# Kernel tuning notes

Measured on AMD Instinct MI355X. Metric: run time of the kernel, lower is better.

The kernel has to match this reference:

```python
"""One inference step (DEPTH layers) of a hybrid chunk-causal streaming encoder.

Each layer is a single mixer sub-layer with two parallel head groups:
  h -> pre-RMSNorm -> ONE combined input projection whose columns are split into
  group A (W_A = 512, 8 heads): gated DeltaNet. Short causal depthwise conv (width 4) + SiLU on
          q/k/v, L2-normed q/k, per-head data-dependent decay g = -exp(A_log) * softplus(a + dt_bias),
          beta = sigmoid(b), delta-rule state S_t = a_t S_{t-1} + k_t beta_t (v_t - a_t S_{t-1}^T k_t)^T,
          o_t = S_t^T q_t (computed in 64-frame blocks, exact per-token recurrence),
          per-head RMSNorm of o times SiLU gate path z_A;
  group B (W_B = 512, 8 heads): chunk-band softmax attention. Frames grouped in chunks of 64;
          each frame reads its own chunk and the previous 8 chunks (576-key band gathered per chunk),
          QK-norm (per-head RMSNorm of q and k), learned per-head bias indexed by clipped
          relative distance, output times SiLU gate path z_B;
  concat(A, B) -> ONE output projection -> residual add;
  then per-layer input embedding: e = RMSNorm(p[i] @ W_ple), h = h + sigmoid(h @ W_gate) * e.

Inputs:
  x_prompt  (BATCH, SEQ, D_MODEL)           first SEQ frames of BATCH new streams (positions 0..SEQ-1)
  x_sample  (DEC_BATCH, DEC_SEQ, D_MODEL)   next frames of DEC_BATCH running streams (positions PAST_LEN..)
  state_conv (DEPTH, DEC_BATCH, CONV_W-1, QKV_A)        last raw q/k/v rows of group A
  state_gdn  (DEPTH, DEC_BATCH, H_A, DK, DV)            gated-delta state matrices
  cache_k, cache_v (DEPTH, DEC_BATCH, min(BAND_PAST, PAST_LEN), H_B, D_B)  newest band K/V rows
  p_prompt (DEPTH, BATCH, SEQ, PLE_DIM), p_sample (DEPTH, DEC_BATCH, DEC_SEQ, PLE_DIM)
  followed by the per-layer weights (leading DEPTH axis).
Returns the tuple
  (y_prompt (BATCH, SEQ, D_MODEL), y_sample (DEC_BATCH, DEC_SEQ, D_MODEL),
   conv_prompt (DEPTH, BATCH, CONV_W-1, QKV_A), gdn_prompt (DEPTH, BATCH, H_A, DK, DV),
   k_prompt, v_prompt (DEPTH, BATCH, min(BAND_PAST, SEQ), H_B, D_B),
   conv_sample (DEPTH, DEC_BATCH, CONV_W-1, QKV_A), gdn_sample (DEPTH, DEC_BATCH, H_A, DK, DV),
   k_sample, v_sample (DEPTH, DEC_BATCH, DEC_SEQ, H_B, D_B))
"""
import math
import jax
import jax.numpy as jnp
from jax import lax
import numpy as np

D_MODEL = 1024
BATCH = 8
SEQ = 8192
DEPTH = 1
DEC_BATCH = 16
DEC_SEQ = 16
PAST_LEN = 2048

CHUNK = 64
PLE_DIM = 256
H_A = 8
DK = 64
DV = 64
W_A = H_A * DV
QKV_A = 2 * H_A * DK + H_A * DV
CONV_W = 4
H_B = 8
D_B = 64
W_B = H_B * D_B
LEFT_CHUNKS = 8
BAND_PAST = LEFT_CHUNKS * CHUNK
MAX_REL = 128
N_REL = 2 * MAX_REL + 1
D_MIX = W_A + W_B
SPLIT_SIZES = (QKV_A, H_A, H_A, W_A, W_B, W_B, W_B, W_B)
D_PROJ = sum(SPLIT_SIZES)
EPS = 1e-6


def rms_norm(x, g):
    xf = x.astype(jnp.float32)
    y = xf * lax.rsqrt(jnp.mean(xf * xf, axis=-1, keepdims=True) + EPS)
    return (y * g.astype(jnp.float32)).astype(x.dtype)


def l2_norm(x):
    xf = x.astype(jnp.float32)
    return (xf * lax.rsqrt(jnp.sum(xf * xf, axis=-1, keepdims=True) + EPS)).astype(x.dtype)


def _gated_delta_blocked(q, k, v, g, beta, s0):
    '''Gated delta rule, exact per-token recurrence evaluated in blocks of min(CHUNK, T).
    q, k: (B,T,H,DK); v: (B,T,H,DV); g (log decay), beta: (B,T,H); s0: (B,H,DK,DV).
    Returns o (B,T,H,DV) and final state (B,H,DK,DV).'''
    b, t, h, _ = q.shape
    dv = v.shape[-1]
    out_dtype, st_dtype = v.dtype, s0.dtype
    blen = min(CHUNK, t)
    n = t // blen
    f32 = jnp.float32

    def blk(a):
        return a.astype(f32).reshape(b, n, blen, h, -1).transpose(0, 3, 1, 2, 4)

    q, k, v = blk(q), blk(k), blk(v)
    g = g.astype(f32).reshape(b, n, blen, h).transpose(0, 3, 1, 2)
    beta = beta.astype(f32).reshape(b, n, blen, h).transpose(0, 3, 1, 2)
    gc = jnp.cumsum(g, axis=-1)
    incl = jnp.tril(jnp.ones((blen, blen), bool))
    strict = jnp.tril(jnp.ones((blen, blen), bool), -1)
    decay = jnp.exp(jnp.where(incl, gc[..., :, None] - gc[..., None, :], -jnp.inf))
    kk = jnp.einsum('bhnid,bhnjd->bhnij', k, k)
    lower = jnp.where(strict, beta[..., :, None] * kk * decay, 0.0) + jnp.eye(blen, dtype=f32)
    rhs = jnp.concatenate([v * beta[..., None], k * (beta * jnp.exp(gc))[..., None]], axis=-1)
    sol = lax.linalg.triangular_solve(lower, rhs, left_side=True, lower=True)
    u, w = sol[..., :dv], sol[..., dv:]
    qk = jnp.einsum('bhnid,bhnjd->bhnij', q, k) * decay
    q_dec = q * jnp.exp(gc)[..., None]
    k_tail = k * jnp.exp(gc[..., -1:] - gc)[..., None]
    g_tot = jnp.exp(gc[..., -1])

    def step(s, xs):
        u_c, w_c, qk_c, qd_c, kt_c, gt_c = xs
        v_new = u_c - jnp.einsum('bhld,bhde->bhle', w_c, s)
        o_c = jnp.einsum('bhld,bhde->bhle', qd_c, s) + jnp.einsum('bhij,bhje->bhie', qk_c, v_new)
        s = s * gt_c[..., None, None] + jnp.einsum('bhld,bhle->bhde', kt_c, v_new)
        return s, o_c

    xs = tuple(jnp.moveaxis(a, 2, 0) for a in (u, w, qk, q_dec, k_tail, g_tot))
    s_fin, o = lax.scan(step, s0.astype(f32), xs)
    o = o.transpose(1, 0, 3, 2, 4).reshape(b, t, h, dv)
    return o.astype(out_dtype), s_fin.astype(st_dtype)


def _rel_bias(table, qpos, kpos):
    rel = jnp.clip(qpos[:, None] - kpos[None, :], -MAX_REL, MAX_REL) + MAX_REL
    return table[:, rel].astype(jnp.float32)


def _softmax_attend(q, k, v, bias, valid=None):
    s = jnp.einsum('bqhd,bkhd->bhqk', q, k).astype(jnp.float32) * (D_B ** -0.5) + bias
    if valid is not None:
        s = jnp.where(valid, s, -jnp.inf)
    p = jax.nn.softmax(s, axis=-1)
    return jnp.einsum('bhqk,bkhd->bqhd', p.astype(v.dtype), v)


def _band_attention_prompt(q, k, v, table):
    '''Each 64-frame chunk attends to its own chunk and the 8 previous chunks. q,k,v: (B,T,H,D).'''
    b, t, h, d = q.shape
    n = t // CHUNK
    span = BAND_PAST + CHUNK
    kpad = jnp.pad(k, ((0, 0), (BAND_PAST, 0), (0, 0), (0, 0)))
    vpad = jnp.pad(v, ((0, 0), (BAND_PAST, 0), (0, 0), (0, 0)))
    bias = _rel_bias(table, BAND_PAST + jnp.arange(CHUNK), jnp.arange(span))
    qc = jnp.moveaxis(q.reshape(b, n, CHUNK, h, d), 1, 0)

    def one(args):
        c, qb = args
        start = c * CHUNK
        kb = lax.dynamic_slice_in_dim(kpad, start, span, axis=1)
        vb = lax.dynamic_slice_in_dim(vpad, start, span, axis=1)
        valid = (start + jnp.arange(span)) >= BAND_PAST
        return _softmax_attend(qb, kb, vb, bias, valid)

    o = lax.map(one, (jnp.arange(n), qc))
    return jnp.moveaxis(o, 0, 1).reshape(b, t, h, d)


def _band_attention_sample(q, k_new, v_new, k_cache, v_cache, table):
    '''New frames start a new chunk: they read the cached band rows and all new rows.'''
    wc = k_cache.shape[1]
    tn = q.shape[1]
    kb = jnp.concatenate([k_cache, k_new], axis=1)
    vb = jnp.concatenate([v_cache, v_new], axis=1)
    bias = _rel_bias(table, wc + jnp.arange(tn), jnp.arange(wc + tn))
    return _softmax_attend(q, kb, vb, bias)


def _layer(h, p_i, conv0, s0, k_cache, v_cache, ln_g, w_in, conv_w, a_log, dt_bias,
           gdn_norm_g, q_norm_g, k_norm_g, rel_bias, w_out, w_ple_proj, ple_norm_g, w_ple_gate):
    b, t, _ = h.shape
    xn = rms_norm(h, ln_g)
    proj = xn @ w_in
    split_at = np.cumsum(SPLIT_SIZES)[:-1].tolist()
    qkv_a, a_raw, b_raw, z_a, q_b, k_b, v_b, z_b = jnp.split(proj, split_at, axis=-1)

    xcat = jnp.concatenate([conv0, qkv_a], axis=1)
    conv = sum(xcat[:, j:j + t] * conv_w[j] for j in range(CONV_W))
    new_conv = xcat[:, xcat.shape[1] - (CONV_W - 1):]
    conv = jax.nn.silu(conv)
    q_a, k_a, v_a = jnp.split(conv, [H_A * DK, 2 * H_A * DK], axis=-1)
    q_a = l2_norm(q_a.reshape(b, t, H_A, DK)) * (DK ** -0.5)
    k_a = l2_norm(k_a.reshape(b, t, H_A, DK))
    v_a = v_a.reshape(b, t, H_A, DV)
    beta = jax.nn.sigmoid(b_raw.astype(jnp.float32))
    g = -jnp.exp(a_log.astype(jnp.float32)) * jax.nn.softplus(
        a_raw.astype(jnp.float32) + dt_bias.astype(jnp.float32))
    o_a, s_new = _gated_delta_blocked(q_a, k_a, v_a, g, beta, s0)
    o_a = rms_norm(o_a, gdn_norm_g).reshape(b, t, W_A) * jax.nn.silu(z_a)

    q_b = rms_norm(q_b.reshape(b, t, H_B, D_B), q_norm_g)
    k_b = rms_norm(k_b.reshape(b, t, H_B, D_B), k_norm_g)
    v_b = v_b.reshape(b, t, H_B, D_B)
    if k_cache is None:
        o_b = _band_attention_prompt(q_b, k_b, v_b, rel_bias)
        keep = min(BAND_PAST, t)
        k_state, v_state = k_b[:, t - keep:], v_b[:, t - keep:]
    else:
        o_b = _band_attention_sample(q_b, k_b, v_b, k_cache, v_cache, rel_bias)
        k_state, v_state = k_b, v_b
    o_b = o_b.reshape(b, t, W_B) * jax.nn.silu(z_b)

    h = h + jnp.concatenate([o_a, o_b], axis=-1) @ w_out
    e = rms_norm(p_i @ w_ple_proj, ple_norm_g)
    h = h + jax.nn.sigmoid(h @ w_ple_gate) * e
    return h, new_conv, s_new, k_state, v_state


def setup_inputs(seed: int = 0) -> dict:
    key = jax.random.key(seed)
    ks = jax.random.split(key, 24)
    f32 = jnp.float32

    def nrm(k, shape, s):
        return jax.random.normal(k, shape, f32) * s

    wc = min(BAND_PAST, PAST_LEN)
    dt = jnp.exp(jax.random.uniform(ks[12], (DEPTH, H_A), f32, math.log(1e-3), math.log(1e-1)))
    return {
        'x_prompt': nrm(ks[0], (BATCH, SEQ, D_MODEL), 1.0),
        'x_sample': nrm(ks[1], (DEC_BATCH, DEC_SEQ, D_MODEL), 1.0),
        'state_conv': nrm(ks[2], (DEPTH, DEC_BATCH, CONV_W - 1, QKV_A), 1.0),
        'state_gdn': nrm(ks[3], (DEPTH, DEC_BATCH, H_A, DK, DV), 0.3),
        'cache_k': nrm(ks[4], (DEPTH, DEC_BATCH, wc, H_B, D_B), 1.0),
        'cache_v': nrm(ks[5], (DEPTH, DEC_BATCH, wc, H_B, D_B), 1.0),
        'p_prompt': nrm(ks[6], (DEPTH, BATCH, SEQ, PLE_DIM), 1.0),
        'p_sample': nrm(ks[7], (DEPTH, DEC_BATCH, DEC_SEQ, PLE_DIM), 1.0),
        'ln_g': 1.0 + nrm(ks[8], (DEPTH, D_MODEL), 0.05),
        'w_in': nrm(ks[9], (DEPTH, D_MODEL, D_PROJ), D_MODEL ** -0.5),
        'conv_w': nrm(ks[10], (DEPTH, CONV_W, QKV_A), CONV_W ** -0.5),
        'a_log': jnp.log(jax.random.uniform(ks[11], (DEPTH, H_A), f32, 1.0, 16.0)),
        'dt_bias': dt + jnp.log(-jnp.expm1(-dt)),
        'gdn_norm_g': 1.0 + nrm(ks[13], (DEPTH, DV), 0.05),
        'q_norm_g': 1.0 + nrm(ks[14], (DEPTH, D_B), 0.05),
        'k_norm_g': 1.0 + nrm(ks[15], (DEPTH, D_B), 0.05),
        'rel_bias': nrm(ks[16], (DEPTH, H_B, N_REL), 0.5),
        'w_out': nrm(ks[17], (DEPTH, D_MIX, D_MODEL), D_MIX ** -0.5),
        'w_ple_proj': nrm(ks[18], (DEPTH, PLE_DIM, D_MODEL), PLE_DIM ** -0.5),
        'ple_norm_g': 1.0 + nrm(ks[19], (DEPTH, D_MODEL), 0.05),
        'w_ple_gate': nrm(ks[20], (DEPTH, D_MODEL, D_MODEL), D_MODEL ** -0.5),
    }


def reference(x_prompt, x_sample, state_conv, state_gdn, cache_k, cache_v, p_prompt, p_sample,
              ln_g, w_in, conv_w, a_log, dt_bias, gdn_norm_g, q_norm_g, k_norm_g, rel_bias,
              w_out, w_ple_proj, ple_norm_g, w_ple_gate):
    hp, hs = x_prompt, x_sample
    bp = x_prompt.shape[0]
    conv_p, gdn_p, kp, vp = [], [], [], []
    conv_s, gdn_s, ksm, vsm = [], [], [], []
    for i in range(DEPTH):
        w_i = (ln_g[i], w_in[i], conv_w[i], a_log[i], dt_bias[i], gdn_norm_g[i], q_norm_g[i],
               k_norm_g[i], rel_bias[i], w_out[i], w_ple_proj[i], ple_norm_g[i], w_ple_gate[i])
        conv0 = jnp.zeros((bp, CONV_W - 1, QKV_A), x_prompt.dtype)
        s0 = jnp.zeros((bp, H_A, DK, DV), x_prompt.dtype)
        hp, c_p, g_p, k_p, v_p = _layer(hp, p_prompt[i], conv0, s0, None, None, *w_i)
        hs, c_s, g_s, k_s, v_s = _layer(hs, p_sample[i], state_conv[i], state_gdn[i],
                                        cache_k[i], cache_v[i], *w_i)
        conv_p.append(c_p); gdn_p.append(g_p); kp.append(k_p); vp.append(v_p)
        conv_s.append(c_s); gdn_s.append(g_s); ksm.append(k_s); vsm.append(v_s)
    conv_prompt = jnp.stack(conv_p)
    gdn_prompt = jnp.stack(gdn_p)
    k_prompt = jnp.stack(kp)
    v_prompt = jnp.stack(vp)
    conv_sample = jnp.stack(conv_s)
    gdn_sample = jnp.stack(gdn_s)
    k_sample = jnp.stack(ksm)
    v_sample = jnp.stack(vsm)
    return (hp, hs, conv_prompt, gdn_prompt, k_prompt, v_prompt,
            conv_sample, gdn_sample, k_sample, v_sample)
```

## Files before the change

### kernel.hip

```cpp
#include <hip/hip_runtime.h>
#include <cstdio>
#include <cstdint>
#ifndef MK_N_LAUNCHES
#define MK_N_LAUNCHES 1
#endif
namespace pg8 {
#define PG8_LAS __attribute__((address_space(3)))
typedef unsigned short bf16_t;
typedef short bf16x8 __attribute__((ext_vector_type(8)));
typedef float f32x4 __attribute__((ext_vector_type(4)));
typedef unsigned u32x4 __attribute__((ext_vector_type(4)));
constexpr int BM = 256, BK = 64, HALF = 128, HTB = HALF * BK * 2  , STAGE_BYTES = 8 * HTB, NXCD = 8, WGM = 8;

__host__ __device__ __forceinline__ int lds_byte(int r, int c) { const int st = (r >> 4) * 2 + (c >> 5), rr = r & 15, cc = c & 31, ob = rr * 64 + cc * 2; return st * 1024 + (ob ^ (((ob >> 9) & 1) << 5)); }
__host__ __device__ __forceinline__ void stage_rc(int b, int& R, int& C) { const int st = b / 1024, sb = b % 1024, swz = sb ^ (((sb >> 9) & 1) << 5); R = (st >> 1) * 16 + swz / 64; C = (st & 1) * 32 + (swz % 64) / 2; }
__host__ __device__ __forceinline__ int perm32(int rho) { const int n = rho >> 4, i = rho & 15; return 8 * (i >> 2) + 4 * n + (i & 3); }

struct Unit { int pm, pn; };
struct Gemm { const bf16_t* A; const bf16_t* Bt; int M, N, K; };

struct StaticOrder {
    int nM, nN, nwg, G, c;
    __host__ __device__ void init(int M, int N, int G_, int c_) { nM = M / BM; nN = N / BM; nwg = nM * nN; G = G_; c = c_; }
    __host__ __device__ bool next(int i, Unit& u) const {
        const long L = (long)i * G + c; if (L >= nwg) return false;
        int wgid = (int)L; { const int q = nwg / NXCD, r = nwg % NXCD, xcd = wgid % NXCD, off = wgid / NXCD; wgid = (xcd < r ? xcd * (q + 1) : r * (q + 1) + (xcd - r) * q) + off; }
        const int nig = WGM * nN, gid = wgid / nig, fm = gid * WGM, gsz = (nM - fm) < WGM ? (nM - fm) : WGM;
        u.pm = fm + ((wgid % nig) % gsz); u.pn = (wgid % nig) / gsz; return true;
    }
    __device__ __forceinline__ void a_ready(const Unit&) const {}
    __device__ __forceinline__ void done(const Unit&) const {}
};

typedef float f32x2c __attribute__((ext_vector_type(2))); typedef __bf16 bf16x2c __attribute__((ext_vector_type(2)));
__device__ __forceinline__ unsigned cvt_pk_bf16_v(float lo, float hi) { const f32x2c v = {lo, hi}; const bf16x2c b = __builtin_convertvector(v, bf16x2c); return __builtin_bit_cast(unsigned, b); }
__device__ __forceinline__ unsigned cvt_pk_bf16(float lo, float hi) { unsigned r; asm volatile("v_cvt_pk_bf16_f32 %0, %1, %2" : "=v"(r) : "v"(lo), "v"(hi)); return r; }
typedef unsigned u32x2 __attribute__((ext_vector_type(2)));
struct EpiProj {
    static constexpr bool PERM = true, AFTER_DRAIN = false;
    bf16_t* qkva; bf16_t* qkvb; bf16_t* z;
    __device__ __forceinline__ void operator()(const f32x4 (&acc)[2][2][4][2], const Unit& u_, int wr, int wc, int fr, int fq) const {
        Unit u = u_; asm volatile("" : "+s"(u.pm), "+s"(u.pn));
        bf16_t* base; int ldc, colt;
        if (u.pn < 6) { base = qkva; ldc = 1536; colt = u.pn * 256; }
        else if (u.pn < 12) { base = qkvb; ldc = 1536; colt = (u.pn - 6) * 256; }
        else { base = z; ldc = 1024; colt = (u.pn - 12) * 256; }
        const int row0 = u.pm * BM + wr * 64 + fr; const int col0 = colt + wc * 32 + 8 * fq;
#pragma unroll
        for (int ai = 0; ai < 2; ++ai)
#pragma unroll
            for (int m = 0; m < 4; ++m) { bf16_t* rowp = base + (size_t)(row0 + ai * HALF + m * 16) * ldc + col0;
#pragma unroll
                for (int bj = 0; bj < 2; ++bj) { const f32x4 v0 = acc[ai][bj][m][0], v1 = acc[ai][bj][m][1];
                    u32x4 w; w.x = cvt_pk_bf16(v0[0], v0[1]); w.y = cvt_pk_bf16(v0[2], v0[3]); w.z = cvt_pk_bf16(v1[0], v1[1]); w.w = cvt_pk_bf16(v1[2], v1[3]);
                    *(u32x4*)(rowp + bj * HALF) = w; } }
    }
};
struct EpiE {
    static constexpr bool PERM = true, AFTER_DRAIN = false;
    bf16_t* E; float* ssq;
    __device__ __forceinline__ void operator()(const f32x4 (&acc)[2][2][4][2], const Unit& u_, int wr, int wc, int fr, int fq) const {
        Unit u = u_; asm volatile("" : "+s"(u.pm), "+s"(u.pn));
        const int row0 = u.pm * BM + wr * 64 + fr; const int col0 = u.pn * BM + wc * 32 + 8 * fq;
#pragma unroll
        for (int ai = 0; ai < 2; ++ai)
#pragma unroll
            for (int m = 0; m < 4; ++m) { const int row = row0 + ai * HALF + m * 16; bf16_t* rowp = E + (size_t)row * 1024 + col0; float s = 0.f;
#pragma unroll
                for (int bj = 0; bj < 2; ++bj) { const f32x4 v0 = acc[ai][bj][m][0], v1 = acc[ai][bj][m][1];
                    s += (v0[0] * v0[0] + v0[1] * v0[1]) + (v0[2] * v0[2] + v0[3] * v0[3]) + (v1[0] * v1[0] + v1[1] * v1[1]) + (v1[2] * v1[2] + v1[3] * v1[3]);
                    u32x4 w; w.x = cvt_pk_bf16(v0[0], v0[1]); w.y = cvt_pk_bf16(v0[2], v0[3]); w.z = cvt_pk_bf16(v1[0], v1[1]); w.w = cvt_pk_bf16(v1[2], v1[3]);
                    *(u32x4*)(rowp + bj * HALF) = w; }
                s += __shfl_xor(s, 16); s += __shfl_xor(s, 32);
                if (fq == 0) atomicAdd(ssq + row, s);
                asm volatile("" ::: "memory"); }
    }
};
struct EpiOut {
    static constexpr bool PERM = false, AFTER_DRAIN = false;
    const float* xp; const float* xs; float* y; bf16_t* h1b;
    __device__ __forceinline__ void operator()(const f32x4 (&acc)[2][2][4][2], const Unit& u_, int wr, int wc, int fr, int fq) const {
        Unit u = u_; asm volatile("" : "+s"(u.pm), "+s"(u.pn));
        const int col0 = u.pn * BM + wc * 32 + 4 * fq;
#pragma unroll
        for (int ai = 0; ai < 2; ++ai)
#pragma unroll
            for (int m = 0; m < 4; ++m) { const int row = u.pm * BM + ai * HALF + wr * 64 + m * 16 + fr;
                const float* xrow = (u.pm < 256) ? xp + (size_t)row * 1024 : xs + (size_t)(row - 65536) * 1024;
#pragma unroll
                for (int bj = 0; bj < 2; ++bj)
#pragma unroll
                    for (int n = 0; n < 2; ++n) { const int col = col0 + bj * HALF + n * 16;
                        const f32x4 h = *(const f32x4*)(xrow + col) + acc[ai][bj][m][n];
                        *(f32x4*)(y + (size_t)row * 1024 + col) = h;
                        u32x2 w; w.x = cvt_pk_bf16(h[0], h[1]); w.y = cvt_pk_bf16(h[2], h[3]); *(u32x2*)(h1b + (size_t)row * 1024 + col) = w; }
                if (m & 1) asm volatile("" ::: "memory"); }
    }
};
struct EpiGate {
    static constexpr bool PERM = false, AFTER_DRAIN = false;
    float* y; const bf16_t* E; const float* ssq; const float* pg;
    __device__ __forceinline__ void operator()(const f32x4 (&acc)[2][2][4][2], const Unit& u_, int wr, int wc, int fr, int fq) const {
        Unit u = u_; asm volatile("" : "+s"(u.pm), "+s"(u.pn));
        const int col0 = u.pn * BM + wc * 32 + 4 * fq;
        f32x4 g4[2][2];
#pragma unroll
        for (int bj = 0; bj < 2; ++bj)
#pragma unroll
            for (int n = 0; n < 2; ++n) g4[bj][n] = *(const f32x4*)(pg + col0 + bj * HALF + n * 16);
#pragma unroll
        for (int ai = 0; ai < 2; ++ai)
#pragma unroll
            for (int m = 0; m < 4; ++m) { const int row = u.pm * BM + ai * HALF + wr * 64 + m * 16 + fr;
                const float rstd = __builtin_amdgcn_rsqf(ssq[row] * (1.0f / 1024.0f) + 1e-6f);
#pragma unroll
                for (int bj = 0; bj < 2; ++bj)
#pragma unroll
                    for (int n = 0; n < 2; ++n) { const int col = col0 + bj * HALF + n * 16; const size_t off = (size_t)row * 1024 + col;
                        const f32x4 h = *(const f32x4*)(y + off); const u32x2 eb = *(const u32x2*)(E + off); const f32x4 a = acc[ai][bj][m][n];
                        f32x4 e; e[0] = __uint_as_float(eb.x << 16); e[1] = __uint_as_float(eb.x & 0xffff0000u); e[2] = __uint_as_float(eb.y << 16); e[3] = __uint_as_float(eb.y & 0xffff0000u);
                        f32x4 o;
#pragma unroll
                        for (int i = 0; i < 4; ++i) { const float sg = __builtin_amdgcn_rcpf(1.0f + __expf(-a[i])); o[i] = h[i] + sg * (e[i] * rstd * g4[bj][n][i]); }
                        *(f32x4*)(y + off) = o; }
                if (m & 1) asm volatile("" ::: "memory"); }
    }
};
struct PanelOrder { int pm, n;
    __device__ __forceinline__ bool next(int i, Unit& u) const { if (i >= n) return false; u.pm = pm; u.pn = i; return true; }
    __device__ __forceinline__ void a_ready(const Unit&) const {}
    __device__ __forceinline__ void done(const Unit&) const {} };
struct EpiOutB {
    static constexpr bool PERM = true, AFTER_DRAIN = false;
    const float* xp; bf16_t* h1b;
    __device__ __forceinline__ void operator()(const f32x4 (&acc)[2][2][4][2], const Unit& u_, int wr, int wc, int fr, int fq) const {
        Unit u = u_; asm volatile("" : "+s"(u.pm), "+s"(u.pn));
        const int row0 = u.pm * BM + wr * 64 + fr; const int col0 = u.pn * BM + wc * 32 + 8 * fq;
#pragma unroll
        for (int ai = 0; ai < 2; ++ai)
#pragma unroll
            for (int m = 0; m < 4; ++m) { const size_t off = (size_t)(row0 + ai * HALF + m * 16) * 1024 + col0;
#pragma unroll
                for (int bj = 0; bj < 2; ++bj) { const f32x4 x0 = *(const f32x4*)(xp + off + bj * HALF), x1 = *(const f32x4*)(xp + off + bj * HALF + 4);
                    const f32x4 v0 = acc[ai][bj][m][0] + x0, v1 = acc[ai][bj][m][1] + x1;
                    u32x4 w; w.x = cvt_pk_bf16(v0[0], v0[1]); w.y = cvt_pk_bf16(v0[2], v0[3]); w.z = cvt_pk_bf16(v1[0], v1[1]); w.w = cvt_pk_bf16(v1[2], v1[3]);
                    *(u32x4*)(h1b + off + bj * HALF) = w; }
                if (m & 1) asm volatile("" ::: "memory"); }
    }
};
struct EpiGateB {
    static constexpr bool PERM = true, AFTER_DRAIN = false;
    float* y; const bf16_t* h1b; const bf16_t* E; const float* ssq; const float* pg;
    __device__ __forceinline__ void operator()(const f32x4 (&acc)[2][2][4][2], const Unit& u_, int wr, int wc, int fr, int fq) const {
        Unit u = u_; asm volatile("" : "+s"(u.pm), "+s"(u.pn));
        const int row0 = u.pm * BM + wr * 64 + fr; const int col0 = u.pn * BM + wc * 32 + 8 * fq;
        f32x4 g4[2][2];
#pragma unroll
        for (int bj = 0; bj < 2; ++bj)
#pragma unroll
            for (int n = 0; n < 2; ++n) g4[bj][n] = *(const f32x4*)(pg + col0 + bj * HALF + 4 * n);
#pragma unroll
        for (int ai = 0; ai < 2; ++ai)
#pragma unroll
            for (int m = 0; m < 4; ++m) { const int row = row0 + ai * HALF + m * 16; const size_t off = (size_t)row * 1024 + col0;
                const float rstd = __builtin_amdgcn_rsqf(ssq[row] * (1.0f / 1024.0f) + 1e-6f);
#pragma unroll
                for (int bj = 0; bj < 2; ++bj) { const u32x4 hb = *(const u32x4*)(h1b + off + bj * HALF), eb = *(const u32x4*)(E + off + bj * HALF);
                    const unsigned hw[4] = {hb.x, hb.y, hb.z, hb.w}, ew[4] = {eb.x, eb.y, eb.z, eb.w};
                    f32x4 o[2];
#pragma unroll
                    for (int i = 0; i < 8; ++i) { const float h = (i & 1) ? __uint_as_float(hw[i >> 1] & 0xffff0000u) : __uint_as_float(hw[i >> 1] << 16);
                        const float ee = (i & 1) ? __uint_as_float(ew[i >> 1] & 0xffff0000u) : __uint_as_float(ew[i >> 1] << 16);
                        const float a = acc[ai][bj][m][i >> 2][i & 3]; const float sg = __builtin_amdgcn_rcpf(1.0f + __expf(-a));
                        o[i >> 2][i & 3] = h + sg * (ee * rstd * g4[bj][i >> 2][i & 3]); }
                    *(f32x4*)(y + off + bj * HALF) = o[0]; *(f32x4*)(y + off + bj * HALF + 4) = o[1]; }
                if (m & 1) asm volatile("" ::: "memory"); }
    }
};
template <class Epi, class Sched, bool ALIGN_EPI = false, bool SP2 = false>
__device__ __forceinline__ void gemm_phase(PG8_LAS unsigned char* lds, const Gemm g, const Sched& S, const Epi& E) {
    int tid_l = threadIdx.x; asm volatile("" : "+v"(tid_l));
    const int tid = tid_l, wid = __builtin_amdgcn_readfirstlane(tid >> 6), lane = tid & 63, wr = wid >> 2, wc = wid & 3, fr = lane & 15, fq = lane >> 4;
    const int K = g.K, nt = K / BK;
    unsigned voffA[2], voffB[2];
#pragma unroll
    for (int i = 0; i < 2; ++i) { int R, C; stage_rc(tid * 16 + i * 8192, R, C); const int Rb = Epi::PERM ? ((R & ~31) + perm32(R & 31)) : R;
        voffA[i] = (unsigned)(R * K + C) * 2u; voffB[i] = (unsigned)(Rb * K + C) * 2u; }
    const size_t kstep = (size_t)(BK * 2);
    const size_t hstep = (size_t)HALF * K * 2;
    const size_t tstep = 2 * hstep;
    const unsigned ldsw = (unsigned)wid * 1024u;
    const int aoff = lds_byte(wr * 64 + fr, fq * 8), boff = lds_byte(wc * 32 + fr, fq * 8);
#define PG8_SA(b, h) (((b) * 2 + (h)) * HTB)
#define PG8_SB(b, h) ((4 + (b) * 2 + (h)) * HTB)
#define PG8_STAGE(bufoff, gbase, voff) do { _Pragma("unroll") for (int _i = 0; _i < 2; ++_i) \
        __builtin_amdgcn_global_load_lds((const unsigned*)((const char*)(gbase) + (voff)[_i]), (PG8_LAS unsigned*)(lds + (bufoff) + ldsw + _i * 8192), 16, 0, 0); } while (0)
#define PG8_LDA(dst, b, h) do { _Pragma("unroll") for (int m = 0; m < 4; ++m) _Pragma("unroll") for (int k = 0; k < 2; ++k) dst[m][k] = *(const PG8_LAS bf16x8*)(lds + PG8_SA(b, h) + aoff + m * 2048 + k * 1024); } while (0)
#define PG8_LDB(dst, b, h) do { _Pragma("unroll") for (int n = 0; n < 2; ++n) _Pragma("unroll") for (int k = 0; k < 2; ++k) dst[n][k] = *(const PG8_LAS bf16x8*)(lds + PG8_SB(b, h) + boff + n * 2048 + k * 1024); } while (0)
#define PG8_MMA(ai, bj, At, Bt) do { __builtin_amdgcn_s_setprio(1); _Pragma("unroll") for (int m = 0; m < 4; ++m) _Pragma("unroll") for (int n = 0; n < 2; ++n) _Pragma("unroll") for (int k = 0; k < 2; ++k) \
        acc[ai][bj][m][n] = __builtin_amdgcn_mfma_f32_16x16x32_bf16(Bt[n][k], At[m][k], acc[ai][bj][m][n], 0, 0, 0); __builtin_amdgcn_s_setprio(0); } while (0)
#define PG8_WAIT_V(n) asm volatile("s_waitcnt vmcnt(" #n ")" ::: "memory")
#define PG8_WAIT_L(n) asm volatile("s_waitcnt lgkmcnt(" #n ")" ::: "memory")
#define PG8_BAR __builtin_amdgcn_s_barrier()
#define PG8_SCHED __builtin_amdgcn_sched_barrier(0)
    Unit cur, nxt; int ui = 0;
    if (!S.next(0, cur)) return;
    f32x4 acc[2][2][4][2];
#pragma unroll
    for (int a = 0; a < 2; ++a)
#pragma unroll
        for (int b = 0; b < 2; ++b)
#pragma unroll
            for (int m = 0; m < 4; ++m)
#pragma unroll
                for (int n = 0; n < 2; ++n) acc[a][b][m][n] = (f32x4){0.f, 0.f, 0.f, 0.f};
    bf16x8 At[4][2], B0[2][2], B1[2][2];
    const char* cA = (const char*)g.A + (size_t)cur.pm * tstep; const char* cB = (const char*)g.Bt + (size_t)cur.pn * tstep;
    S.a_ready(cur);
    if constexpr (SP2) {
        PG8_STAGE(PG8_SB(0, 0), cB, voffB); PG8_STAGE(PG8_SB(0, 1), cB + hstep, voffB); PG8_STAGE(PG8_SA(0, 0), cA, voffA); PG8_STAGE(PG8_SA(0, 1), cA + hstep, voffA);
        if (wr == 1) PG8_BAR;
        PG8_WAIT_V(2); PG8_BAR;
        PG8_STAGE(PG8_SB(1, 0), cB + kstep, voffB); PG8_STAGE(PG8_SA(1, 0), cA + kstep, voffA); PG8_STAGE(PG8_SB(1, 1), cB + hstep + kstep, voffB);
        PG8_WAIT_V(6); PG8_BAR;
    } else {
        PG8_STAGE(PG8_SB(0, 0), cB, voffB); PG8_STAGE(PG8_SA(0, 0), cA, voffA); PG8_STAGE(PG8_SB(0, 1), cB + hstep, voffB); PG8_STAGE(PG8_SA(0, 1), cA + hstep, voffA);
        if (wr == 1) PG8_BAR;
        PG8_WAIT_V(4); PG8_BAR;
        PG8_STAGE(PG8_SB(1, 0), cB + kstep, voffB); PG8_STAGE(PG8_SA(1, 0), cA + kstep, voffA); PG8_STAGE(PG8_SB(1, 1), cB + hstep + kstep, voffB);
        PG8_WAIT_V(6); PG8_BAR;
    }
    for (;;) {
        const bool has_next = S.next(ui + 1, nxt);
        const char* nA = has_next ? (const char*)g.A + (size_t)nxt.pm * tstep : cA; const char* nB = has_next ? (const char*)g.Bt + (size_t)nxt.pn * tstep : cB;
        for (int t = 0; t < nt; t += 2) {
            const bool last = (t == nt - 2);
            const char* a1 = cA + (size_t)(t + 1) * kstep;
            const char* a2 = last ? nA : cA + (size_t)(t + 2) * kstep; const char* b2 = last ? nB : cB + (size_t)(t + 2) * kstep;
            const char* a3 = a2 + kstep; const char* b3 = b2 + kstep;
            if (last && has_next) S.a_ready(nxt);
            if constexpr (SP2) {
            PG8_LDB(B0, 0, 0); PG8_LDB(B1, 0, 1); PG8_SCHED; PG8_LDA(At, 0, 0); PG8_STAGE(PG8_SA(1, 1), a1 + hstep, voffA);
            PG8_WAIT_V(8); PG8_WAIT_L(0); PG8_BAR; PG8_MMA(0, 0, At, B0); PG8_MMA(0, 1, At, B1); PG8_BAR; PG8_SCHED;
            PG8_LDA(At, 0, 1); PG8_STAGE(PG8_SB(0, 0), b2, voffB); PG8_STAGE(PG8_SB(0, 1), b2 + hstep, voffB); PG8_STAGE(PG8_SA(0, 0), a2, voffA);
            PG8_WAIT_V(8); PG8_WAIT_L(0); PG8_BAR; PG8_MMA(1, 0, At, B0); PG8_MMA(1, 1, At, B1); PG8_BAR; PG8_SCHED;
            PG8_LDB(B0, 1, 0); PG8_LDB(B1, 1, 1); PG8_SCHED; PG8_LDA(At, 1, 0); PG8_STAGE(PG8_SA(0, 1), a2 + hstep, voffA);
            PG8_WAIT_V(8); PG8_WAIT_L(0); PG8_BAR; PG8_MMA(0, 0, At, B0); PG8_MMA(0, 1, At, B1); PG8_BAR; PG8_SCHED;
            PG8_LDA(At, 1, 1); PG8_STAGE(PG8_SB(1, 0), b3, voffB); PG8_STAGE(PG8_SB(1, 1), b3 + hstep, voffB); PG8_STAGE(PG8_SA(1, 0), a3, voffA);
            PG8_WAIT_V(8); PG8_WAIT_L(0); PG8_BAR; PG8_MMA(1, 0, At, B0); PG8_MMA(1, 1, At, B1); PG8_BAR; PG8_SCHED;
            } else {
            PG8_LDB(B0, 0, 0); PG8_SCHED; PG8_LDA(At, 0, 0); PG8_STAGE(PG8_SA(1, 1), a1 + hstep, voffA);
            PG8_WAIT_L(8); PG8_BAR; PG8_WAIT_L(0); PG8_MMA(0, 0, At, B0); PG8_BAR; PG8_SCHED;
            PG8_LDB(B1, 0, 1); PG8_STAGE(PG8_SB(0, 0), b2, voffB);
            PG8_BAR; PG8_WAIT_L(0); PG8_MMA(0, 1, At, B1); PG8_BAR;
            PG8_LDA(At, 0, 1); PG8_STAGE(PG8_SA(0, 0), a2, voffA);
            PG8_BAR; PG8_WAIT_L(0); PG8_MMA(1, 0, At, B0); PG8_BAR; PG8_SCHED;
            PG8_STAGE(PG8_SB(0, 1), b2 + hstep, voffB);
            PG8_WAIT_V(6); PG8_BAR; PG8_MMA(1, 1, At, B1); PG8_BAR;
            PG8_LDB(B0, 1, 0); PG8_SCHED; PG8_LDA(At, 1, 0); PG8_STAGE(PG8_SA(0, 1), a2 + hstep, voffA);
            PG8_WAIT_L(8); PG8_BAR; PG8_WAIT_L(0); PG8_MMA(0, 0, At, B0); PG8_BAR; PG8_SCHED;
            PG8_LDB(B1, 1, 1); PG8_STAGE(PG8_SB(1, 0), b3, voffB);
            PG8_BAR; PG8_WAIT_L(0); PG8_MMA(0, 1, At, B1); PG8_BAR;
            PG8_LDA(At, 1, 1); PG8_STAGE(PG8_SA(1, 0), a3, voffA);
            PG8_BAR; PG8_WAIT_L(0); PG8_MMA(1, 0, At, B0); PG8_BAR; PG8_SCHED;
            PG8_STAGE(PG8_SB(1, 1), b3 + hstep, voffB);
            PG8_WAIT_V(6); PG8_BAR; PG8_MMA(1, 1, At, B1); PG8_BAR;
            }
        }
        if constexpr (ALIGN_EPI) { if (wr == 0) PG8_BAR; }
        if constexpr (!Epi::AFTER_DRAIN) { E(acc, cur, wr, wc, fr, fq); S.done(cur); }
        if (!has_next) break;
#pragma unroll
        for (int a = 0; a < 2; ++a)
#pragma unroll
            for (int b = 0; b < 2; ++b)
#pragma unroll
                for (int m = 0; m < 4; ++m)
#pragma unroll
                    for (int n = 0; n < 2; ++n) acc[a][b][m][n] = (f32x4){0.f, 0.f, 0.f, 0.f};
        cur = nxt; cA = nA; cB = nB; ++ui;
        if constexpr (ALIGN_EPI) { if (wr == 1) PG8_BAR; }
    }
    PG8_WAIT_V(0);
    if constexpr (!ALIGN_EPI) { if (wr == 0) PG8_BAR; }
    PG8_BAR;
    if constexpr (Epi::AFTER_DRAIN) { E.fused(acc, cur, wr, wc, fr, fq, lds, wid, lane); S.done(cur); }
#undef PG8_SA
#undef PG8_SB
#undef PG8_STAGE
#undef PG8_LDA
#undef PG8_LDB
#undef PG8_MMA
#undef PG8_WAIT_V
#undef PG8_WAIT_L
#undef PG8_BAR
#undef PG8_SCHED
}
}

#ifndef PG8_SP2
#define PG8_SP2 true
#endif
#ifndef PG8_ALIGN
#define PG8_ALIGN true
#endif
constexpr int NWAVES = 8;
constexpr int DM = 1024, TP = 8192, NBP = 8, MP = NBP * TP, NBS = 16, TS = 16, MS = NBS * TS, M = MP + MS;
constexpr int NCU = NBP * 128 + NBS;
constexpr int LDW_IN = 4112;
constexpr size_t O_Y = 0, O_CP = 67371008, O_GP = 67407872, O_KP = 67670016, O_VP = 69767168, O_CS = 71864320, O_GS = 71938048, O_KS = 72462336, O_VS = 72593408, O_END = 72724480;
constexpr size_t MiB = 1u << 20;
constexpr size_t WS_CTL = 0, CTL_ZERO_BYTES = 64 * 1024;
constexpr size_t WS_WIN = 1 * MiB, WS_WOUT = 9 * MiB, WS_WGATE = 11 * MiB, WS_WPLE = 13 * MiB;
constexpr size_t WS_WAB = 13 * MiB + 768 * 1024;
constexpr size_t WS_G = 14 * MiB, WS_BETA = 17 * MiB, WS_GT = 20 * MiB, WS_SSQ = 20 * MiB + 512 * 1024;
constexpr size_t WS_PB = 21 * MiB;
constexpr size_t WS_Z = 54 * MiB;
constexpr size_t WS_QKVA = 183 * MiB;
constexpr size_t WS_QKVB = 376 * MiB;
constexpr size_t WS_OPS = 569 * MiB;
constexpr size_t WS_QF = 894 * MiB;
constexpr size_t WS_KFS = 958 * MiB, WS_VFS = 968 * MiB, WS_QFS = 978 * MiB, WS_OAS = 979 * MiB, WS_END = 980 * MiB;
constexpr size_t WS_MIX = WS_QKVA, WS_H1B = WS_QKVB, WS_XN = WS_OPS, WS_E = WS_OPS;
constexpr size_t YO_KF = 0, YO_VF = 64 * MiB, YO_OA = 128 * MiB;
constexpr int CW_BAR = 4096, CW_ATT = 8192, CW_BP = 12288;
constexpr int OPS_UNIT = 40960, OPS_W = 0, OPS_KT = 8192, OPS_QD = 16384, OPS_QK = 24576, OPS_U = 32768;
constexpr int RING_BYTES = 131072, LDSCTL_OFF = RING_BYTES, MISC_OFF = LDSCTL_OFF + 320, LDS_BYTES = 163840;

#define GAS __attribute__((address_space(1)))
#define LAS __attribute__((address_space(3)))
typedef unsigned short bf16;
typedef unsigned v4u __attribute__((ext_vector_type(4)));
typedef unsigned v2u __attribute__((ext_vector_type(2)));
typedef float f32x4 __attribute__((ext_vector_type(4)));
typedef float f32x16 __attribute__((ext_vector_type(16)));
typedef short bf16x8 __attribute__((ext_vector_type(8)));
typedef GAS unsigned gu32;
#define RLX_AGENT __ATOMIC_RELAXED, __HIP_MEMORY_SCOPE_AGENT
#define LDS_WAIT() asm volatile("s_waitcnt lgkmcnt(0)" ::: "memory")
__device__ __forceinline__ unsigned pk2(float lo, float hi) { return pg8::cvt_pk_bf16_v(lo, hi); }
__device__ __forceinline__ float bflo(unsigned w) { return __uint_as_float(w << 16); }
__device__ __forceinline__ float bfhi(unsigned w) { return __uint_as_float(w & 0xffff0000u); }
__device__ __forceinline__ float bf1(unsigned short b) { return __uint_as_float((unsigned)b << 16); }
__device__ __forceinline__ float siluf(float x) { return x * __builtin_amdgcn_rcpf(1.0f + __expf(-x)); }
__device__ __forceinline__ void glds16_asm(const void* gsrc, LAS unsigned char* lds_dst, bool nt) {
    unsigned keep; const unsigned d = (unsigned)__builtin_amdgcn_readfirstlane((int)(unsigned)(uintptr_t)lds_dst);
    if (nt) asm volatile("s_mov_b32 %0, m0\n\ts_mov_b32 m0, %2\n\ts_nop 0\n\tglobal_load_lds_dwordx4 %1, off nt\n\ts_mov_b32 m0, %0" : "=&s"(keep) : "v"(gsrc), "s"(d) : "memory");
    else    asm volatile("s_mov_b32 %0, m0\n\ts_mov_b32 m0, %2\n\ts_nop 0\n\tglobal_load_lds_dwordx4 %1, off\n\ts_mov_b32 m0, %0" : "=&s"(keep) : "v"(gsrc), "s"(d) : "memory");
}
__device__ __forceinline__ float wave_sum(float v) {
#pragma unroll
    for (int o = 1; o < 64; o <<= 1) v += __shfl_xor(v, o);
    return v;
}
#define XB_TMO      128
#define XB_XCNT(j)  (256  + 64 * (j))
#define XB_XSUB(j)  (1280 + 64 * (j))
#define XB_XGEN(j)  (2304 + 64 * (j))
#define XB_TOP      3328
#define XB_TOPGEN   3392
#define XCD_BAR_WORDS 3456
#define XB_SPIN_CAP (1u << 18)

__device__ __forceinline__ unsigned xb_ld(unsigned* p)              { return __hip_atomic_load(p, __ATOMIC_RELAXED, __HIP_MEMORY_SCOPE_AGENT); }
__device__ __forceinline__ unsigned xb_add(unsigned* p, unsigned v) { return __hip_atomic_fetch_add(p, v, __ATOMIC_RELAXED, __HIP_MEMORY_SCOPE_AGENT); }
__device__ __forceinline__ unsigned xb_xcc_id() { return (unsigned)__builtin_amdgcn_s_getreg((3 << 11) | 20) & 0xFu; }
#define XB_SPIN(cond, bar) do { unsigned _sp = 0; while (cond) { __builtin_amdgcn_s_sleep(1); \
    if ((++_sp & 255u) == 0u) { if (xb_ld(&(bar)[XB_TMO])) break; if (_sp > XB_SPIN_CAP) { atomicAdd(&(bar)[XB_TMO], 1u); break; } } } } while (0)

struct XcdBarrier {
    unsigned* bar; unsigned x;
    volatile LAS unsigned* st;
};

__device__ __forceinline__ XcdBarrier xcd_barrier_post(unsigned* bar, volatile LAS unsigned* st) {
    XcdBarrier b; b.bar = bar; b.x = xb_xcc_id(); b.st = st;
    if (threadIdx.x == 0) (void)xb_add(&bar[XB_XCNT(b.x)], 1u);
    return b;
}
__device__ __forceinline__ void xcd_barrier_complete(unsigned* bar, unsigned x, unsigned& nloc, unsigned& nx) {
    const unsigned G = gridDim.x * gridDim.y * gridDim.z;
    unsigned sum, cnt, mine, sp = 0u;
    for (;;) {
        sum = 0u; cnt = 0u; mine = 0u;
#pragma unroll
        for (unsigned j = 0; j < 16; ++j) { const unsigned c = xb_ld(&bar[XB_XCNT(j)]); sum += c; cnt += (c > 0u) ? 1u : 0u; mine = (j == x) ? c : mine; }
        if (sum == G) break;
        __builtin_amdgcn_s_sleep(1);
        if ((++sp & 255u) == 0u) { if (xb_ld(&bar[XB_TMO])) break; if (sp > XB_SPIN_CAP) { atomicAdd(&bar[XB_TMO], 1u); break; } }
    }
    nloc = mine > 0u ? mine : 1u; nx = cnt > 0u ? cnt : 1u;
}

__device__ __forceinline__ void xcd_barrier(const XcdBarrier& b) {
    asm volatile("s_waitcnt vmcnt(0)" ::: "memory");
    __syncthreads();
    if (threadIdx.x == 0) {
        unsigned* bar = b.bar;
        __builtin_amdgcn_s_waitcnt(0);
        unsigned nloc = b.st[0], nx = b.st[1];
        if (nloc == 0u) { xcd_barrier_complete(bar, b.x, nloc, nx); b.st[0] = nloc; b.st[1] = nx; }
        const unsigned old = xb_add(&bar[XB_XSUB(b.x)], 1u);
        const unsigned gen = old / nloc;
        if (old + 1u == (gen + 1u) * nloc) {
            __builtin_amdgcn_fence(__ATOMIC_RELEASE, "agent");
            asm volatile("s_waitcnt vmcnt(0)" ::: "memory");
            const unsigned og = xb_add(&bar[XB_TOP], 1u);
            const unsigned tg = og / nx;
            if (og + 1u == (tg + 1u) * nx) xb_add(&bar[XB_TOPGEN], 1u);
            else XB_SPIN(xb_ld(&bar[XB_TOPGEN]) == tg, bar);
            __builtin_amdgcn_fence(__ATOMIC_ACQUIRE, "agent");
            xb_add(&bar[XB_XGEN(b.x)], 1u);
            asm volatile("s_waitcnt vmcnt(0)" ::: "memory");
        } else {
            XB_SPIN(xb_ld(&bar[XB_XGEN(b.x)]) == gen, bar);
            __builtin_amdgcn_fence(__ATOMIC_ACQUIRE, "agent");
            asm volatile("s_waitcnt vmcnt(0)" ::: "memory");
        }
    }
    __syncthreads();
}

struct Params {
    const float* x_p; const float* x_s; const float* state_conv; const float* state_gdn; const float* cache_k; const float* cache_v;
    const float* p_p; const float* p_s; const float* ln_g; const float* w_in; const float* conv_w; const float* a_log; const float* dt_bias;
    const float* gdn_g; const float* qn_g; const float* kn_g; const float* rel_bias; const float* w_out; const float* w_ple; const float* ple_g; const float* w_gate;
    float* out; unsigned char* ws; int ph_lo, ph_hi, flags, pad;
};
__device__ __forceinline__ f32x4 mfma16(bf16x8 a, bf16x8 b, f32x4 c) { return __builtin_amdgcn_mfma_f32_16x16x32_bf16(a, b, c, 0, 0, 0); }
__device__ __forceinline__ f32x16 mfma32(bf16x8 a, bf16x8 b, f32x16 c) { return __builtin_amdgcn_mfma_f32_32x32x16_bf16(a, b, c, 0, 0, 0); }
__device__ __forceinline__ bf16x8 pack8(f32x4 a, f32x4 b) { v4u w; w.x = pk2(a[0], a[1]); w.y = pk2(a[2], a[3]); w.z = pk2(b[0], b[1]); w.w = pk2(b[2], b[3]); return __builtin_bit_cast(bf16x8, w); }
__device__ __forceinline__ void unpack8(v4u w, float (&f)[8]) { f[0] = bflo(w.x); f[1] = bfhi(w.x); f[2] = bflo(w.y); f[3] = bfhi(w.y); f[4] = bflo(w.z); f[5] = bfhi(w.z); f[6] = bflo(w.w); f[7] = bfhi(w.w); }
__device__ __forceinline__ v4u packf8(const float (&f)[8]) { v4u w; w.x = pk2(f[0], f[1]); w.y = pk2(f[2], f[3]); w.z = pk2(f[4], f[5]); w.w = pk2(f[6], f[7]); return w; }

__device__ __forceinline__ void p0_tile(const float* W, int ldw, int srccol0, bf16* WT, int K, int dstrow0, int k0, LAS float* scr, int lane) {
#pragma unroll 8
    for (int i = 0; i < 32; ++i) { const int kk = 2 * i + (lane >> 5); scr[kk * 33 + (lane & 31)] = W[(size_t)(k0 + kk) * ldw + srccol0 + (lane & 31)]; }
    LDS_WAIT(); asm volatile("" ::: "memory");
    const int c = lane & 7;
#pragma unroll
    for (int j = 0; j < 4; ++j) { const int n = (lane >> 3) + 8 * j; const LAS float* s = scr + (8 * c) * 33 + n;
        v4u o; o.x = pk2(s[0 * 33], s[1 * 33]); o.y = pk2(s[2 * 33], s[3 * 33]); o.z = pk2(s[4 * 33], s[5 * 33]); o.w = pk2(s[6 * 33], s[7 * 33]);
        *(v4u*)(WT + (size_t)(dstrow0 + n) * K + k0 + 8 * c) = o; }
    LDS_WAIT(); asm volatile("" ::: "memory");
}
__device__ __forceinline__ void phase0(const Params& P, LAS unsigned char* lds, int tid, int lane, int wave, int G) {
    unsigned char* ws = P.ws;
    const int gw = blockIdx.x * NWAVES + wave, NGW = G * NWAVES;
    LAS float* scr = (LAS float*)(lds + wave * 16384);
    bf16* WIN = (bf16*)(ws + WS_WIN); bf16* WOUT = (bf16*)(ws + WS_WOUT); bf16* WGATE = (bf16*)(ws + WS_WGATE); bf16* WPLE = (bf16*)(ws + WS_WPLE);
    constexpr int I_IN = 128 * 16, I_SQ = 32 * 16, I_PLE = 32 * 4, NITEMS = I_IN + 2 * I_SQ + I_PLE;
    for (int it = gw; it < NITEMS; it += NGW) {
        int r = it;
        if (r < I_IN) { const int n0 = 32 * (r & 127), kb = r >> 7; const int src = n0 < 1536 ? n0 : (n0 < 3072 ? n0 + 528 : (n0 < 3584 ? n0 - 1520 : n0 + 16));
            p0_tile(P.w_in, LDW_IN, src, WIN, 1024, n0, 64 * kb, scr, lane); continue; }
        r -= I_IN;
        if (r < I_SQ) { p0_tile(P.w_out, 1024, 32 * (r & 31), WOUT, 1024, 32 * (r & 31), 64 * (r >> 5), scr, lane); continue; }
        r -= I_SQ;
        if (r < I_SQ) { p0_tile(P.w_gate, 1024, 32 * (r & 31), WGATE, 1024, 32 * (r & 31), 64 * (r >> 5), scr, lane); continue; }
        r -= I_SQ;
        p0_tile(P.w_ple, 1024, 32 * (r & 31), WPLE, 256, 32 * (r & 31), 64 * (r >> 5), scr, lane);
    }
    {
        bf16* WAB = (bf16*)(ws + WS_WAB);
        for (int idx = blockIdx.x * 512 + tid; idx < 16384; idx += G * 512) { const int k = idx >> 4, c = idx & 15; WAB[c * 1024 + k] = (bf16)(pk2(P.w_in[(size_t)k * LDW_IN + 1536 + c], 0.f) & 0xffffu); }
    }
    f32x4 lg[4];
#pragma unroll
    for (int j = 0; j < 4; ++j) lg[j] = ((const f32x4*)P.ln_g)[64 * j + lane];
    bf16* XN = (bf16*)(ws + WS_XN);
    f32x4 vnx[4];
    if (gw < M) { const float* xr0 = gw < MP ? P.x_p + (size_t)gw * 1024 : P.x_s + (size_t)(gw - MP) * 1024;
#pragma unroll
        for (int j = 0; j < 4; ++j) vnx[j] = ((const f32x4*)xr0)[64 * j + lane]; }
    for (int m = gw; m < M; m += NGW) {
        f32x4 v[4]; float ss = 0.f;
#pragma unroll
        for (int j = 0; j < 4; ++j) { v[j] = vnx[j]; ss += (v[j][0] * v[j][0] + v[j][1] * v[j][1]) + (v[j][2] * v[j][2] + v[j][3] * v[j][3]); }
        { const int mn = m + NGW; if (mn < M) { const float* xrn = mn < MP ? P.x_p + (size_t)mn * 1024 : P.x_s + (size_t)(mn - MP) * 1024;
#pragma unroll
            for (int j = 0; j < 4; ++j) vnx[j] = ((const f32x4*)xrn)[64 * j + lane]; } }
        ss = wave_sum(ss);
        const float rstd = 1.0f / sqrtf(ss * (1.0f / 1024.0f) + 1e-6f);
        v2u* o8 = (v2u*)(XN + (size_t)m * 1024) + lane;
#pragma unroll
        for (int j = 0; j < 4; ++j) { v[j] = v[j] * rstd * lg[j]; v2u o; o.x = pk2(v[j][0], v[j][1]); o.y = pk2(v[j][2], v[j][3]); o8[64 * j] = o; }
    }
    bf16* PB = (bf16*)(ws + WS_PB);
    for (int m0 = gw; m0 < M; m0 += 4 * NGW) {
        f32x4 pv[4];
#pragma unroll
        for (int k = 0; k < 4; ++k) { const int m = m0 + k * NGW; if (m < M) { const float* prow = m < MP ? P.p_p + (size_t)m * 256 : P.p_s + (size_t)(m - MP) * 256; pv[k] = ((const f32x4*)prow)[lane]; } }
#pragma unroll
        for (int k = 0; k < 4; ++k) { const int m = m0 + k * NGW; if (m < M) { v2u o; o.x = pk2(pv[k][0], pv[k][1]); o.y = pk2(pv[k][2], pv[k][3]); ((v2u*)(PB + (size_t)m * 256))[lane] = o; } }
    }
    float* ssq = (float*)(ws + WS_SSQ);
    for (int i = blockIdx.x * 512 + tid; i < M; i += G * 512) ssq[i] = 0.f;
}
constexpr int QB_OFF = 0, KB_OFF = 9216, VB_OFF = 18432, XQK_OFF = 27648, XW_OFF = 27648, RAW_OFF = 27648  , LM_OFF = 36864, SC_OFF = 54272, DI_OFF = 55552, CW_OFF = 59648, HEAD_LDS = 62720;
struct GdnItem { int cu, s, c, L, m0; bool smp; };
__device__ __forceinline__ GdnItem gdn_item(int item) { GdnItem I; I.cu = item >> 2; I.smp = I.cu >= 1024; I.s = I.smp ? I.cu - 1024 : I.cu >> 7; I.c = I.smp ? 0 : I.cu & 127; I.L = I.smp ? 16 : 64; I.m0 = I.smp ? MP + I.s * 16 : I.s * TP + I.c * 64; return I; }
__device__ __forceinline__ void split4(f32x4 x, f32x4& hi, f32x4& lo) {
#pragma unroll
    for (int i = 0; i < 4; ++i) { const float h = __uint_as_float(pk2(x[i], 0.f) << 16); hi[i] = h; lo[i] = x[i] - h; }
}
__device__ __forceinline__ void gdn_prep_all(const Params& P, LAS unsigned char* lds, int tid, int lane, int wave, int G) {
    const int hh = wave >> 2, tih = tid & 255, wq = wave & 3;
    LAS unsigned char* hb = lds + hh * HEAD_LDS;
    LAS float* sc = (LAS float*)(hb + SC_OFF);
    const float* Gd = (const float*)(P.ws + WS_G); const float* Bd = (const float*)(P.ws + WS_BETA); float* GT = (float*)(P.ws + WS_GT);
    const bf16* QKVA = (const bf16*)(P.ws + WS_QKVA);
    const int t1 = tih >> 2, cg = tih & 3;
    v4u pre[7]; float gpre = 0.f, bpre = 0.f;
    int cw_hp = -1;
    const f32x4 z4 = {0.f, 0.f, 0.f, 0.f};
#define GDN_PREFETCH(itemv) do { const GdnItem J = gdn_item(itemv); const int hJ = 2 * ((itemv) & 3) + hh; \
        _Pragma("unroll") for (int k = 0; k < 7; ++k) { const int q = tih + 256 * k, rr = q / 24, pc = q - rr * 24, r = rr - 3, col = (pc >> 3) * 512 + hJ * 64 + (pc & 7) * 8; \
            v4u w = {0u, 0u, 0u, 0u}; \
            if (q < 1608 && r < J.L) { \
                if (r >= 0 || (!J.smp && J.c > 0)) w = *(const v4u*)(QKVA + (size_t)((long)J.m0 + r) * 1536 + col); \
                else if (J.smp) { const float* sp = P.state_conv + ((size_t)J.s * 3 + rr) * 1536 + col; const f32x4 a = ((const f32x4*)sp)[0], b = ((const f32x4*)sp)[1]; \
                    w.x = pk2(a[0], a[1]); w.y = pk2(a[2], a[3]); w.z = pk2(b[0], b[1]); w.w = pk2(b[2], b[3]); } } \
            pre[k] = w; } \
        if (wq == 0) { gpre = 0.f; bpre = 0.f; if (lane < J.L) { gpre = Gd[(size_t)(J.m0 + lane) * 8 + hJ]; bpre = Bd[(size_t)(J.m0 + lane) * 8 + hJ]; } } } while (0)
    if ((int)blockIdx.x < NCU * 4) GDN_PREFETCH((int)blockIdx.x);
#pragma unroll 1
    for (int item = blockIdx.x; item < NCU * 4; item += G) {
        const GdnItem I = gdn_item(item); const int hp = item & 3, h = 2 * hp + hh;
        if (hp != cw_hp) {
            __syncthreads();
            for (int idx = tih; idx < 768; idx += 256) { const int j = idx / 192, cc = idx % 192; ((LAS float*)(hb + CW_OFF))[idx] = P.conv_w[j * 1536 + (cc >> 6) * 512 + h * 64 + (cc & 63)]; }
            cw_hp = hp;
            __syncthreads();
        }
#pragma unroll
        for (int k = 0; k < 7; ++k) { const int q = tih + 256 * k; if (q < 1608) *(LAS v4u*)(hb + RAW_OFF + q * 16) = pre[k]; }
        __syncthreads();
        if (wq == 0) {
            const int t = lane; float v = gpre;
#pragma unroll
            for (int off = 1; off < 64; off <<= 1) { const float o = __shfl_up(v, off); if (lane >= off) v += o; }
            const float glast = __shfl(v, 63);
            const float eg = expf(v);
            sc[t] = v; sc[64 + t] = bpre; sc[128 + t] = eg; sc[192 + t] = expf(glast - v); sc[256 + t] = bpre * eg;
            if (t == 0) GT[I.cu * 8 + h] = expf(glast);
        }
#ifdef PROBE_PREFIX
        if (!(P.flags & 256))
#endif
        {
            const int t = t1;
#pragma unroll
            for (int p = 0; p < 3; ++p) {
                float acc[16];
#pragma unroll
                for (int i = 0; i < 16; ++i) acc[i] = 0.f;
#pragma unroll
                for (int j = 0; j < 4; ++j) {
                    float rw[16];
                    { const LAS v4u* rp = (const LAS v4u*)(hb + RAW_OFF + (t + j) * 384 + (p * 64 + 16 * cg) * 2);
                      float f0[8], f1[8]; unpack8(rp[0], f0); unpack8(rp[1], f1);
#pragma unroll
                      for (int i = 0; i < 8; ++i) { rw[i] = f0[i]; rw[8 + i] = f1[i]; } }
                    const LAS float* cwj = (const LAS float*)(hb + CW_OFF) + j * 192 + p * 64 + 16 * cg;
#pragma unroll
                    for (int i4 = 0; i4 < 4; ++i4) { const f32x4 w = ((const LAS f32x4*)cwj)[i4];
                        acc[4 * i4] += rw[4 * i4] * w[0]; acc[4 * i4 + 1] += rw[4 * i4 + 1] * w[1]; acc[4 * i4 + 2] += rw[4 * i4 + 2] * w[2]; acc[4 * i4 + 3] += rw[4 * i4 + 3] * w[3]; }
                }
                float ss = 0.f;
#pragma unroll
                for (int i = 0; i < 16; ++i) { acc[i] = siluf(acc[i]); ss += acc[i] * acc[i]; }
                ss += __shfl_xor(ss, 1); ss += __shfl_xor(ss, 2);
                float scale = 1.f;
                if (p == 0) scale = 0.125f * __builtin_amdgcn_rsqf(ss + 1e-6f); else if (p == 1) scale = __builtin_amdgcn_rsqf(ss + 1e-6f);
                if (t >= I.L) scale = 0.f;
                v4u o0, o1;
                o0.x = pk2(acc[0] * scale, acc[1] * scale); o0.y = pk2(acc[2] * scale, acc[3] * scale); o0.z = pk2(acc[4] * scale, acc[5] * scale); o0.w = pk2(acc[6] * scale, acc[7] * scale);
                o1.x = pk2(acc[8] * scale, acc[9] * scale); o1.y = pk2(acc[10] * scale, acc[11] * scale); o1.z = pk2(acc[12] * scale, acc[13] * scale); o1.w = pk2(acc[14] * scale, acc[15] * scale);
                LAS v4u* dst = (LAS v4u*)(hb + p * 9216 + t * 144 + cg * 32);
                dst[0] = o0; dst[1] = o1;
            }
        }
        if (item + G < NCU * 4) GDN_PREFETCH(item + G);
        __syncthreads();
#ifdef PROBE_PREFIX
        if (!(P.flags & 512))
#endif
        {
            const int i = lane & 15, q4 = lane >> 4;
            const LAS unsigned char* kbp = hb + KB_OFF; const LAS unsigned char* qbp = hb + QB_OFF;
#pragma unroll
            for (int k3 = 0; k3 < 3; ++k3) {
                const int idx = wq + 4 * k3;
                if (idx < 10) {
                    const int rho = (idx >= 6) ? 3 : ((idx >= 3) ? 2 : ((idx >= 1) ? 1 : 0)), rp = idx - (rho * (rho + 1)) / 2;
                    bf16x8 ka[2], qa[2], kf[2];
#pragma unroll
                    for (int s2 = 0; s2 < 2; ++s2) { ka[s2] = *(const LAS bf16x8*)(kbp + (16 * rho + i) * 144 + 64 * s2 + 16 * q4); qa[s2] = *(const LAS bf16x8*)(qbp + (16 * rho + i) * 144 + 64 * s2 + 16 * q4);
                        kf[s2] = *(const LAS bf16x8*)(kbp + (16 * rp + i) * 144 + 64 * s2 + 16 * q4); }
                    f32x4 akk = z4, aqk = z4;
#pragma unroll
                    for (int s2 = 0; s2 < 2; ++s2) { akk = mfma16(ka[s2], kf[s2], akk); aqk = mfma16(qa[s2], kf[s2], aqk); }
                    const int tc = 16 * rp + i; const float gcol = sc[tc];
#pragma unroll
                    for (int r = 0; r < 4; ++r) { const int t = 16 * rho + 4 * q4 + r; const float dec = __expf(fminf(sc[t] - gcol, 0.f));
                        const float lv = (tc < t) ? sc[64 + t] * akk[r] * dec : 0.f; const float qv = (tc <= t) ? aqk[r] * dec : 0.f;
                        *(LAS float*)(hb + LM_OFF + t * 272 + tc * 4) = lv;
                        *(LAS unsigned short*)(hb + XQK_OFF + t * 144 + tc * 2) = (unsigned short)(pk2(qv, 0.f) & 0xffffu); }
                }
            }
#pragma unroll
            for (int rp = 1; rp < 4; ++rp) if (rp > wq) {
                const int tc = 16 * rp + i;
#pragma unroll
                for (int r = 0; r < 4; ++r) { const int t = 16 * wq + 4 * q4 + r; *(LAS unsigned short*)(hb + XQK_OFF + t * 144 + tc * 2) = 0; }
            }
        }
        __syncthreads();
        unsigned char* ops = P.ws + WS_OPS + ((size_t)I.cu * 8 + h) * OPS_UNIT;
#ifdef PROBE_PREFIX
        if (!(P.flags & 1024))
#endif
        if (wq == 0) {
            const int b = lane >> 4, c = lane & 15;
            float d[16];
#pragma unroll
            for (int i = 0; i < 16; ++i) {
                float a0 = (i == c) ? 1.f : 0.f;
#pragma unroll
                for (int k = 0; k < (i + 3) / 4; ++k) { const f32x4 l4 = *(const LAS f32x4*)(hb + LM_OFF + (16 * b + i) * 272 + (16 * b + 4 * k) * 4);
#pragma unroll
                    for (int e = 0; e < 4; ++e) if (4 * k + e < i) a0 -= l4[e] * d[4 * k + e]; }
                d[i] = a0;
            }
#pragma unroll
            for (int i = 0; i < 16; ++i) *(LAS float*)(hb + DI_OFF + ((b * 16 + i) * 16 + c) * 4) = d[i];
        } else {
            const int i = lane & 15, q4 = lane >> 4, kind = wq - 1;
#pragma unroll 1
            for (int fr = 0; fr < 8; ++fr) {
                const int rho = fr >> 1, s2 = fr & 1, row = 16 * rho + i;
                v4u o; unsigned char* dst; int frp = fr;
                if (kind == 0) { const v2u lo = *(const LAS v2u*)(hb + XQK_OFF + row * 144 + (32 * s2 + 4 * q4) * 2), hi = *(const LAS v2u*)(hb + XQK_OFF + row * 144 + (32 * s2 + 16 + 4 * q4) * 2);
                    o.x = lo.x; o.y = lo.y; o.z = hi.x; o.w = hi.y; dst = ops + OPS_QK;
                    frp = (fr == 0) ? 0 : (fr == 2) ? 1 : (fr >= 4) ? fr - 2 : (fr == 1 ? 6 : 7); }
                else if (kind == 1) { const v2u lo = *(const LAS v2u*)(hb + QB_OFF + row * 144 + (32 * s2 + 4 * q4) * 2), hi = *(const LAS v2u*)(hb + QB_OFF + row * 144 + (32 * s2 + 16 + 4 * q4) * 2);
                    const float e = sc[128 + row];
                    o.x = pk2(bflo(lo.x) * e, bfhi(lo.x) * e); o.y = pk2(bflo(lo.y) * e, bfhi(lo.y) * e); o.z = pk2(bflo(hi.x) * e, bfhi(hi.x) * e); o.w = pk2(bflo(hi.y) * e, bfhi(hi.y) * e); dst = ops + OPS_QD; }
                else { float vv[8];
#pragma unroll
                    for (int e = 0; e < 8; ++e) { const int t = 32 * s2 + 16 * (e >> 2) + 4 * q4 + (e & 3); vv[e] = bf1(*(const LAS unsigned short*)(hb + KB_OFF + t * 144 + (16 * rho + i) * 2)) * sc[192 + t]; }
                    o = packf8(vv); dst = ops + OPS_KT; }
                *(v4u*)(dst + (frp * 64 + lane) * 16) = o;
            }
        }
        __syncthreads();
#ifdef PROBE_PREFIX
        if (!(P.flags & 2048))
#endif
        {
            const int l15 = lane & 15, q4 = lane >> 4;
            const LAS unsigned char* src = hb + (wq < 2 ? VB_OFF : KB_OFF); const LAS float* scl = sc + (wq < 2 ? 64 : 256);
            f32x4 X[4][2];
#pragma unroll
            for (int b = 0; b < 4; ++b) {
                f32x4 acc[2];
#pragma unroll
                for (int ct = 0; ct < 2; ++ct) { const int col = 32 * (wq & 1) + 16 * ct + l15;
#pragma unroll
                    for (int r = 0; r < 4; ++r) { const int t = 16 * b + 4 * q4 + r; acc[ct][r] = bf1(*(const LAS unsigned short*)(src + t * 144 + col * 2)) * scl[t]; } }
#pragma unroll
                for (int pr = 0; pr < 2; ++pr) {
                    const int m0 = 2 * pr, m1 = 2 * pr + 1;
                    if (m0 < b) {
                        f32x4 l0 = *(const LAS f32x4*)(hb + LM_OFF + (16 * b + l15) * 272 + (16 * m0 + 4 * q4) * 4), l1 = z4;
                        if (m1 < b) l1 = *(const LAS f32x4*)(hb + LM_OFF + (16 * b + l15) * 272 + (16 * m1 + 4 * q4) * 4);
                        const bf16x8 An = pack8(-l0, -l1);
#pragma unroll
                        for (int ct = 0; ct < 2; ++ct) acc[ct] = mfma16(An, pack8(X[m0][ct], (m1 < b) ? X[m1][ct] : z4), acc[ct]);
                    }
                }
                const f32x4 dv = *(const LAS f32x4*)(hb + DI_OFF + ((b * 16 + l15) * 16 + 4 * q4) * 4);
                const bf16x8 Dn = pack8(dv, z4);
#pragma unroll
                for (int ct = 0; ct < 2; ++ct) X[b][ct] = mfma16(Dn, pack8(acc[ct], z4), z4);
            }
            if (wq < 2) {
#pragma unroll
                for (int b = 0; b < 4; ++b)
#pragma unroll
                    for (int ct = 0; ct < 2; ++ct) { const int slice = 2 * (wq & 1) + ct; v2u o; o.x = pk2(X[b][ct][0], X[b][ct][1]); o.y = pk2(X[b][ct][2], X[b][ct][3]);
                        *(v2u*)(ops + OPS_U + ((slice * 4 + b) * 64 + lane) * 8) = o; }
            } else {
#pragma unroll
                for (int b = 0; b < 4; ++b)
#pragma unroll
                    for (int ct = 0; ct < 2; ++ct) { const int col = 32 * (wq & 1) + 16 * ct + l15;
#pragma unroll
                        for (int r = 0; r < 4; ++r) *(LAS unsigned short*)(hb + XW_OFF + (16 * b + 4 * q4 + r) * 144 + col * 2) = (unsigned short)(pk2(X[b][ct][r], 0.f) & 0xffffu); }
            }
        }
        __syncthreads();
        {
            const int i = lane & 15, q4 = lane >> 4;
#pragma unroll
            for (int ff = 0; ff < 2; ++ff) { const int fr = wq * 2 + ff, rho = fr >> 1, s2 = fr & 1, row = 16 * rho + i;
                const v2u lo = *(const LAS v2u*)(hb + XW_OFF + row * 144 + (32 * s2 + 4 * q4) * 2), hi = *(const LAS v2u*)(hb + XW_OFF + row * 144 + (32 * s2 + 16 + 4 * q4) * 2);
                v4u o; o.x = lo.x; o.y = lo.y; o.z = hi.x; o.w = hi.y;
                *(v4u*)(ops + OPS_W + (fr * 64 + lane) * 16) = o; }
        }
        __syncthreads();
    }
#undef GDN_PREFETCH
}
__device__ __forceinline__ void bprep_item(const Params& P, LAS unsigned char* lds, int item, int tid, int lane, int wave) {
    int mode, s, c = 0, pi = 0;
    if (item < 1024) { mode = 0; s = item >> 7; c = item & 127; } else if (item < NCU) { mode = 1; s = item - 1024; } else { mode = 2; s = (item - NCU) >> 3; pi = (item - NCU) & 7; }
    const int tl = tid >> 3, part = tid & 7, kk = part >> 1, hh2 = part & 1, l31 = tl & 31;
    const bf16* QKVB = (const bf16*)(P.ws + WS_QKVB);
    unsigned char* yscr = (unsigned char*)P.out;
    const bool valid = (mode == 1) ? (tl < 16) : true;
    const long m = (mode == 0) ? (long)s * TP + c * 64 + tl : (long)MP + s * 16 + tl;
    size_t kvblk, qblk = 0; unsigned char *kdst, *vdst, *qdst = nullptr;
    if (mode == 0) { kvblk = (size_t)(m >> 5); qblk = kvblk; kdst = yscr + YO_KF; vdst = yscr + YO_VF; qdst = P.ws + WS_QF; }
    else if (mode == 1) { kvblk = (size_t)s * 18 + 16 + (tl >> 5); qblk = (size_t)s * 2 + (tl >> 5); kdst = P.ws + WS_KFS; vdst = P.ws + WS_VFS; qdst = P.ws + WS_QFS; }
    else { kvblk = (size_t)s * 18 + 2 * pi + (tl >> 5); kdst = P.ws + WS_KFS; vdst = P.ws + WS_VFS; }
    const size_t piece = (size_t)kk * 1024 + (size_t)(hh2 * 32 + l31) * 16;
    float qg[8], kg[8];
#pragma unroll
    for (int i = 0; i < 8; ++i) { qg[i] = P.qn_g[8 * part + i]; kg[i] = P.kn_g[8 * part + i]; }
#pragma unroll 1
    for (int hb4 = 0; hb4 < 8; hb4 += 4) {
        v4u wq_[4], wk_[4], wv_[4]; f32x4 ck_[4][2], cv_[4][2];
#pragma unroll
        for (int hi = 0; hi < 4; ++hi) { const int h = hb4 + hi;
            if (mode != 2) { wq_[hi] = wk_[hi] = wv_[hi] = (v4u){0u, 0u, 0u, 0u};
                if (valid) { const bf16* rp = QKVB + (size_t)m * 1536 + h * 64 + 8 * part; wq_[hi] = *(const v4u*)rp; wk_[hi] = *(const v4u*)(rp + 512); wv_[hi] = *(const v4u*)(rp + 1024); } }
            else { const size_t co = (((size_t)s * 512 + 64 * pi + tl) * 8 + h) * 64 + 8 * part;
                ck_[hi][0] = ((const f32x4*)(P.cache_k + co))[0]; ck_[hi][1] = ((const f32x4*)(P.cache_k + co))[1]; cv_[hi][0] = ((const f32x4*)(P.cache_v + co))[0]; cv_[hi][1] = ((const f32x4*)(P.cache_v + co))[1]; } }
#pragma unroll
        for (int hi = 0; hi < 4; ++hi) { const int h = hb4 + hi;
            float f[8];
            if (mode != 2) {
                unpack8(wq_[hi], f); float ss = 0.f;
#pragma unroll
                for (int i = 0; i < 8; ++i) ss += f[i] * f[i];
                ss += __shfl_xor(ss, 1); ss += __shfl_xor(ss, 2); ss += __shfl_xor(ss, 4);
                float rstd = __builtin_amdgcn_rsqf(ss * (1.0f / 64.0f) + 1e-6f);
#pragma unroll
                for (int i = 0; i < 8; ++i) f[i] = f[i] * (rstd * 0.18033688011f) * qg[i];
                *(v4u*)(qdst + (qblk * 8 + h) * 4096 + piece) = packf8(f);
                unpack8(wk_[hi], f); ss = 0.f;
#pragma unroll
                for (int i = 0; i < 8; ++i) ss += f[i] * f[i];
                ss += __shfl_xor(ss, 1); ss += __shfl_xor(ss, 2); ss += __shfl_xor(ss, 4);
                rstd = __builtin_amdgcn_rsqf(ss * (1.0f / 64.0f) + 1e-6f);
#pragma unroll
                for (int i = 0; i < 8; ++i) f[i] = f[i] * rstd * kg[i];
            } else { f[0] = ck_[hi][0][0]; f[1] = ck_[hi][0][1]; f[2] = ck_[hi][0][2]; f[3] = ck_[hi][0][3]; f[4] = ck_[hi][1][0]; f[5] = ck_[hi][1][1]; f[6] = ck_[hi][1][2]; f[7] = ck_[hi][1][3]; }
            *(v4u*)(kdst + (kvblk * 8 + h) * 4096 + piece) = packf8(f);
            {
                float* ko = nullptr;
                if (mode == 0) { const int ts = c * 64 + tl; if (ts >= TP - 512) ko = P.out + O_KP + (((size_t)s * 512 + (ts - (TP - 512))) * 8 + h) * 64 + 8 * part; }
                else if (mode == 1 && valid) ko = P.out + O_KS + (((size_t)s * 16 + tl) * 8 + h) * 64 + 8 * part;
                if (ko) { ((f32x4*)ko)[0] = (f32x4){f[0], f[1], f[2], f[3]}; ((f32x4*)ko)[1] = (f32x4){f[4], f[5], f[6], f[7]}; }
            }
            if (mode != 2) unpack8(wv_[hi], f);
            else { f[0] = cv_[hi][0][0]; f[1] = cv_[hi][0][1]; f[2] = cv_[hi][0][2]; f[3] = cv_[hi][0][3]; f[4] = cv_[hi][1][0]; f[5] = cv_[hi][1][1]; f[6] = cv_[hi][1][2]; f[7] = cv_[hi][1][3]; }
            {
                float* vo = nullptr;
                if (mode == 0) { const int ts = c * 64 + tl; if (ts >= TP - 512) vo = P.out + O_VP + (((size_t)s * 512 + (ts - (TP - 512))) * 8 + h) * 64 + 8 * part; }
                else if (mode == 1 && valid) vo = P.out + O_VS + (((size_t)s * 16 + tl) * 8 + h) * 64 + 8 * part;
                if (vo) { ((f32x4*)vo)[0] = (f32x4){f[0], f[1], f[2], f[3]}; ((f32x4*)vo)[1] = (f32x4){f[4], f[5], f[6], f[7]}; }
            }
            *(LAS v4u*)(lds + (h * 64 + tl) * 144 + part * 16) = packf8(f);
        }
    }
    __syncthreads();
    {
        const size_t blk0 = (mode == 0) ? (size_t)((s * TP + c * 64) >> 5) : (mode == 1 ? (size_t)s * 18 + 16 : (size_t)s * 18 + 2 * pi);
        const int l31v = lane & 31, hhv = lane >> 5;
#pragma unroll 1
        for (int it = 0; it < 8; ++it) {
            const int frag = it * 8 + wave, s2 = frag & 1, dt = (frag >> 1) & 1, h = (frag >> 2) & 7, blkl = frag >> 5;
            float vv[8];
#pragma unroll
            for (int e = 0; e < 8; ++e) { const int key = 32 * blkl + 16 * s2 + 8 * (e >> 2) + 4 * hhv + (e & 3);
                vv[e] = bf1(*(const LAS unsigned short*)(lds + (h * 64 + key) * 144 + (32 * dt + l31v) * 2)); }
            *(v4u*)(vdst + ((blk0 + blkl) * 8 + h) * 4096 + (size_t)(dt * 2 + s2) * 1024 + lane * 16) = packf8(vv);
        }
    }
    __syncthreads();
}
__device__ __forceinline__ void conv_state_out(const Params& P, int tid, int G) {
    const bf16* QKVA = (const bf16*)(P.ws + WS_QKVA);
    for (int idx = blockIdx.x * 512 + tid; idx < 24 * 3 * 1536; idx += G * 512) {
        const int col = idx % 1536, j = (idx / 1536) % 3, sq = idx / (3 * 1536);
        if (sq < 8) P.out[O_CP + ((size_t)sq * 3 + j) * 1536 + col] = bf1(QKVA[((size_t)sq * TP + TP - 3 + j) * 1536 + col]);
        else { const int s = sq - 8; P.out[O_CS + ((size_t)s * 3 + j) * 1536 + col] = bf1(QKVA[((size_t)MP + s * 16 + 13 + j) * 1536 + col]); }
    }
}
__device__ __forceinline__ void scan_chain(const Params& P, bool smp, int s, int h, int sl, int lane) {
    const int l15 = lane & 15, q4 = lane >> 4, e = 16 * sl + l15;
    const int cu0 = smp ? 1024 + s : s * 128, nsteps = smp ? 1 : 128;
    f32x4 S[4];
#pragma unroll
    for (int tau = 0; tau < 4; ++tau)
#pragma unroll
        for (int r = 0; r < 4; ++r) S[tau][r] = smp ? P.state_gdn[(((size_t)s * 8 + h) * 64 + 16 * tau + 4 * q4 + r) * 64 + e] : 0.f;
    const float* GT = (const float*)(P.ws + WS_GT);
    float* OA = (float*)((unsigned char*)P.out + YO_OA); float* OAS = (float*)(P.ws + WS_OAS);
#pragma unroll 1
    for (int n = 0; n < nsteps; ++n) {
        const int cu = cu0 + n; const unsigned char* ops = P.ws + WS_OPS + ((size_t)cu * 8 + h) * OPS_UNIT;
        const float gt = GT[cu * 8 + h];
        const bf16x8* Wf = (const bf16x8*)(ops + OPS_W) + lane; const bf16x8* KT = (const bf16x8*)(ops + OPS_KT) + lane;
        const bf16x8* QD = (const bf16x8*)(ops + OPS_QD) + lane; const bf16x8* QK = (const bf16x8*)(ops + OPS_QK) + lane;
        const v2u* Up = (const v2u*)(ops + OPS_U) + (sl * 4) * 64 + lane;
        bf16x8 Sb[2]; Sb[0] = pack8(S[0], S[1]); Sb[1] = pack8(S[2], S[3]);
        f32x4 vn[4];
#pragma unroll
        for (int tau = 0; tau < 4; ++tau) { f32x4 av = {0.f, 0.f, 0.f, 0.f}; av = mfma16(Wf[(2 * tau) * 64], Sb[0], av); av = mfma16(Wf[(2 * tau + 1) * 64], Sb[1], av);
            const v2u ub = Up[tau * 64]; const f32x4 u = {bflo(ub.x), bfhi(ub.x), bflo(ub.y), bfhi(ub.y)}; vn[tau] = u - av; }
        bf16x8 Vb[2]; Vb[0] = pack8(vn[0], vn[1]); Vb[1] = pack8(vn[2], vn[3]);
        f32x4 ao[4];
#pragma unroll
        for (int tau = 0; tau < 4; ++tau) { f32x4 a = {0.f, 0.f, 0.f, 0.f}; a = mfma16(QD[(2 * tau) * 64], Sb[0], a); a = mfma16(QD[(2 * tau + 1) * 64], Sb[1], a);
            a = mfma16(QK[((tau < 2) ? tau : 2 * tau - 2) * 64], Vb[0], a); if (tau >= 2) a = mfma16(QK[(2 * tau - 1) * 64], Vb[1], a); ao[tau] = a; }
#pragma unroll
        for (int tau = 0; tau < 4; ++tau) { f32x4 a = S[tau] * gt; a = mfma16(KT[(2 * tau) * 64], Vb[0], a); a = mfma16(KT[(2 * tau + 1) * 64], Vb[1], a); S[tau] = a; }
        if (!smp) { float* op = OA + ((size_t)s * TP + n * 64) * 512 + h * 64 + e;
#pragma unroll
            for (int tau = 0; tau < 4; ++tau)
#pragma unroll
                for (int r = 0; r < 4; ++r) op[(size_t)(16 * tau + 4 * q4 + r) * 512] = ao[tau][r];
        } else { float* op = OAS + ((size_t)s * 16) * 512 + h * 64 + e;
#pragma unroll
            for (int r = 0; r < 4; ++r) op[(size_t)(4 * q4 + r) * 512] = ao[0][r]; }
    }
    float* so = P.out + (smp ? O_GS : O_GP) + (((size_t)s * 8 + h) * 64) * 64 + e;
#pragma unroll
    for (int tau = 0; tau < 4; ++tau)
#pragma unroll
        for (int r = 0; r < 4; ++r) so[(size_t)(16 * tau + 4 * q4 + r) * 64] = S[tau][r];
}
constexpr int SR_SLOT = 30720, SR_NS = 4, OT_A = 122880, OT_B = 131584, ZT_OFF = 139776;
__device__ __forceinline__ void scan_prompt_wg(const Params& P, LAS unsigned char* lds, int s, int h, int wave, int lane) {
    constexpr int NST = 128;
    const unsigned char* ops0 = P.ws + WS_OPS + ((size_t)(s * 128) * 8 + h) * OPS_UNIT;
    const size_t step_stride = (size_t)8 * OPS_UNIT;
#define SCAN_BAR() do { asm volatile("" ::: "memory"); __builtin_amdgcn_s_barrier(); asm volatile("" ::: "memory"); } while (0)
    if (wave >= 4) {
        const int lw = wave - 4;
        const int np = (lw < 2) ? 8 : 7, p0 = (lw < 2) ? 8 * lw : 16 + 7 * (lw - 2);
        const unsigned char* src = ops0 + (size_t)p0 * 1024 + lane * 16;
#define SCAN_ISSUE(n, slot) do { const unsigned char* s_ = src + (size_t)(n) * step_stride; LAS unsigned char* d_ = lds + (slot) * SR_SLOT + p0 * 1024; \
        _Pragma("unroll") for (int i_ = 0; i_ < 7; ++i_) glds16_asm(s_ + i_ * 1024, d_ + i_ * 1024, true  ); \
        if (lw < 2) glds16_asm(s_ + 7 * 1024, d_ + 7 * 1024, true); } while (0)
        const int ftid = lw * 64 + lane, ft = ftid >> 2, fp = ftid & 3;
        float gg[16];
#pragma unroll
        for (int i = 0; i < 16; ++i) gg[i] = P.gdn_g[16 * fp + i];
        bf16* Mr = (bf16*)(P.ws + WS_MIX) + ((size_t)s * TP + ft) * 1024 + h * 64 + 16 * fp;
        const unsigned char* zsrc = (const unsigned char*)((const bf16*)(P.ws + WS_Z) + ((size_t)s * TP + 16 * lw + (lane >> 3)) * 1024 + h * 64) + (lane & 7) * 16;
#define SCAN_ZISSUE(n) do { const unsigned char* z_ = zsrc + (size_t)(n) * 64 * 2048; LAS unsigned char* d_ = lds + ZT_OFF + ((n) & 1) * 8192 + (2 * lw) * 1024; \
        glds16_asm(z_, d_, false); glds16_asm(z_ + 8 * 2048, d_ + 1024, false); } while (0)
#pragma unroll
        for (int i = 0; i < 16; ++i) asm volatile("" : "+v"(gg[i]));
        SCAN_ZISSUE(0);
        SCAN_ISSUE(0, 0); SCAN_ISSUE(1, 1); SCAN_ISSUE(2, 2);
        if (lw < 2) asm volatile("s_waitcnt vmcnt(16)" ::: "memory"); else asm volatile("s_waitcnt vmcnt(14)" ::: "memory");
        SCAN_BAR();
        int slot = 3;
#pragma unroll 1
        for (int n = 0; n <= NST; ++n) {
            if (n >= 1) {
                const LAS unsigned char* ot = lds + (((n - 1) & 1) ? OT_B : OT_A) + ft * 128 + fp * 32;
                const LAS unsigned char* zt = lds + ZT_OFF + ((n - 1) & 1) * 8192 + ft * 128 + fp * 32;
                float o[16], zf[16]; { float t0[8], t1[8]; unpack8(*(const LAS v4u*)ot, t0); unpack8(*(const LAS v4u*)(ot + 16), t1);
#pragma unroll
                    for (int i = 0; i < 8; ++i) { o[i] = t0[i]; o[8 + i] = t1[i]; }
                    unpack8(*(const LAS v4u*)zt, t0); unpack8(*(const LAS v4u*)(zt + 16), t1);
#pragma unroll
                    for (int i = 0; i < 8; ++i) { zf[i] = t0[i]; zf[8 + i] = t1[i]; } }
                float ss = 0.f;
#pragma unroll
                for (int i = 0; i < 16; ++i) ss += o[i] * o[i];
                ss += __shfl_xor(ss, 1); ss += __shfl_xor(ss, 2);
                const float rstd = __builtin_amdgcn_rsqf(ss * (1.0f / 64.0f) + 1e-6f);
                float r[16];
#pragma unroll
                for (int i = 0; i < 16; ++i) r[i] = o[i] * rstd * gg[i] * siluf(zf[i]);
                bf16* mp = Mr + (size_t)(n - 1) * 64 * 1024;
                v4u w0, w1; w0.x = pk2(r[0], r[1]); w0.y = pk2(r[2], r[3]); w0.z = pk2(r[4], r[5]); w0.w = pk2(r[6], r[7]); w1.x = pk2(r[8], r[9]); w1.y = pk2(r[10], r[11]); w1.z = pk2(r[12], r[13]); w1.w = pk2(r[14], r[15]);
                *(v4u*)mp = w0; *(v4u*)(mp + 8) = w1;
            }
            if (n < NST) {
                asm volatile("s_waitcnt lgkmcnt(0)" ::: "memory");
                if (n + 1 < NST) SCAN_ZISSUE(n + 1);
                if (n + 3 < NST) SCAN_ISSUE(n + 3, slot);
                if (n >= 2 && n + 3 < NST) { if (lw < 2) asm volatile("s_waitcnt vmcnt(20)" ::: "memory"); else asm volatile("s_waitcnt vmcnt(18)" ::: "memory"); }
                else asm volatile("s_waitcnt vmcnt(0)" ::: "memory");
                slot = (slot == SR_NS - 1) ? 0 : slot + 1;
                SCAN_BAR();
            }
        }
#undef SCAN_ZISSUE
#undef SCAN_ISSUE
    } else {
        const int sl = wave, l15 = lane & 15, q4 = lane >> 4, e = 16 * sl + l15;
        f32x4 S[4];
#pragma unroll
        for (int tau = 0; tau < 4; ++tau) S[tau] = (f32x4){0.f, 0.f, 0.f, 0.f};
        const float* GT = (const float*)(P.ws + WS_GT) + (size_t)(s * 128) * 8 + h;
        const v2u* Ug = (const v2u*)(ops0 + OPS_U) + (sl * 4) * 64 + lane;
        v2u ua[4], ub[4];
#pragma unroll
        for (int tau = 0; tau < 4; ++tau) { ua[tau] = Ug[tau * 64]; ub[tau] = (Ug + step_stride / 8)[tau * 64]; }
        SCAN_BAR();
        int slot = 0;
        float gt = GT[0];
#pragma unroll 1
        for (int n = 0; n < NST; ++n) {
            const LAS unsigned char* ops = lds + slot * SR_SLOT;
            const float gtn = (n + 1 < NST) ? GT[(size_t)(n + 1) * 8] : 0.f;
            v2u uc[4];
#pragma unroll
            for (int tau = 0; tau < 4; ++tau) uc[tau] = (n + 2 < NST) ? (Ug + (size_t)(n + 2) * (step_stride / 8))[tau * 64] : (v2u){0u, 0u};
            const LAS bf16x8* Wf = (const LAS bf16x8*)(ops + OPS_W) + lane; const LAS bf16x8* KT = (const LAS bf16x8*)(ops + OPS_KT) + lane;
            const LAS bf16x8* QD = (const LAS bf16x8*)(ops + OPS_QD) + lane; const LAS bf16x8* QK = (const LAS bf16x8*)(ops + OPS_QK) + lane;
            bf16x8 Sb[2]; Sb[0] = pack8(S[0], S[1]); Sb[1] = pack8(S[2], S[3]);
            f32x4 vn[4];
#pragma unroll
            for (int tau = 0; tau < 4; ++tau) { f32x4 av = {0.f, 0.f, 0.f, 0.f}; av = mfma16(Wf[(2 * tau) * 64], Sb[0], av); av = mfma16(Wf[(2 * tau + 1) * 64], Sb[1], av);
                const f32x4 u = {bflo(ua[tau].x), bfhi(ua[tau].x), bflo(ua[tau].y), bfhi(ua[tau].y)}; vn[tau] = u - av; }
            bf16x8 Vb[2]; Vb[0] = pack8(vn[0], vn[1]); Vb[1] = pack8(vn[2], vn[3]);
            f32x4 ao[4];
#pragma unroll
            for (int tau = 0; tau < 4; ++tau) { f32x4 a = {0.f, 0.f, 0.f, 0.f}; a = mfma16(QD[(2 * tau) * 64], Sb[0], a); a = mfma16(QD[(2 * tau + 1) * 64], Sb[1], a);
                a = mfma16(QK[((tau < 2) ? tau : 2 * tau - 2) * 64], Vb[0], a); if (tau >= 2) a = mfma16(QK[(2 * tau - 1) * 64], Vb[1], a); ao[tau] = a; }
#pragma unroll
            for (int tau = 0; tau < 4; ++tau) { f32x4 a = S[tau] * gt; a = mfma16(KT[(2 * tau) * 64], Vb[0], a); a = mfma16(KT[(2 * tau + 1) * 64], Vb[1], a); S[tau] = a; }
            LAS unsigned char* ot = lds + ((n & 1) ? OT_B : OT_A) + e * 2;
#pragma unroll
            for (int tau = 0; tau < 4; ++tau)
#pragma unroll
                for (int r = 0; r < 4; ++r) *(LAS unsigned short*)(ot + (16 * tau + 4 * q4 + r) * 128) = (unsigned short)(pk2(ao[tau][r], 0.f) & 0xffffu);
            gt = gtn;
#pragma unroll
            for (int tau = 0; tau < 4; ++tau) { ua[tau] = ub[tau]; ub[tau] = uc[tau]; }
            slot = (slot == SR_NS - 1) ? 0 : slot + 1;
            asm volatile("s_waitcnt lgkmcnt(0)" ::: "memory");
            SCAN_BAR();
        }
        float* so = P.out + O_GP + (((size_t)s * 8 + h) * 64) * 64 + e;
#pragma unroll
        for (int tau = 0; tau < 4; ++tau)
#pragma unroll
            for (int r = 0; r < 4; ++r) so[(size_t)(16 * tau + 4 * q4 + r) * 64] = S[tau][r];
    }
#undef SCAN_BAR
}
#ifdef PROBE_PREFIX
#define PROBE_NOEXP (P.flags & 4096)
#define PROBE_NOPV (P.flags & 8192)
#else
#define PROBE_NOEXP 0
#define PROBE_NOPV 0
#endif
constexpr int TAB_LD = 704, TAB_OFF = 131584;
__device__ __forceinline__ float wave_max(float v) {
#pragma unroll
    for (int o = 1; o < 64; o <<= 1) v = fmaxf(v, __shfl_xor(v, o));
    return v;
}
__device__ __forceinline__ void attn_setup(const Params& P, LAS unsigned char* lds, int tid) {
    LAS float* tab = (LAS float*)(lds + TAB_OFF); LAS float* mh = tab + 8 * TAB_LD;
    const int lane = tid & 63, h = tid >> 6;
    const float gq = wave_max(fabsf(P.qn_g[lane])), gk = wave_max(fabsf(P.kn_g[lane]));
    float tb = -1e30f;
    for (int i = lane; i < 257; i += 64) tb = fmaxf(tb, P.rel_bias[h * 257 + i]);
    tb = wave_max(tb);
    if (lane == 0) mh[h] = 8.0f * gq * gk + tb;
    __syncthreads();
    { float tv[11];
#pragma unroll
      for (int k = 0; k < 11; ++k) { const int idx = tid + 512 * k, hh = idx / TAB_LD, r = idx - hh * TAB_LD; tv[k] = P.rel_bias[hh * 257 + (r > 256 ? 256 : r)]; }
#pragma unroll
      for (int k = 0; k < 11; ++k) { const int idx = tid + 512 * k, hh = idx / TAB_LD; tab[idx] = (tv[k] - mh[hh]) * 1.44269504089f; } }
    __syncthreads();
}
__device__ __forceinline__ void attn_unit(const Params& P, const LAS float* tabh, LAS unsigned char* ring, int cu, int h, int lane) {
    const bool smp = cu >= 1024; const int s = smp ? cu - 1024 : cu >> 7; const int c = smp ? 0 : cu & 127;
    const int l31 = lane & 31, hh = lane >> 5;
    const unsigned char* yscr = (const unsigned char*)P.out;
    const unsigned char* qb_ = smp ? P.ws + WS_QFS + ((size_t)(s * 2) * 8 + h) * 4096 : P.ws + WS_QF + ((size_t)(s * 256 + 2 * c) * 8 + h) * 4096;
    const long kblk0 = smp ? (long)s * 18 : (long)s * 256 + 2 * (c - 8);
    const unsigned char* kb_ = (smp ? P.ws + WS_KFS : yscr + YO_KF) + h * 4096;
    const unsigned char* vb_ = (smp ? P.ws + WS_VFS : yscr + YO_VF) + h * 4096;
    bf16x8 qf[2][4];
#pragma unroll
    for (int qb = 0; qb < 2; ++qb)
#pragma unroll
        for (int kk = 0; kk < 4; ++kk) qf[qb][kk] = *(const bf16x8*)(qb_ + (size_t)qb * 32768 + kk * 1024 + lane * 16);
    f32x16 oacc[2][2]; float lsum[2] = {0.f, 0.f};
#pragma unroll
    for (int qb = 0; qb < 2; ++qb)
#pragma unroll
        for (int dt = 0; dt < 2; ++dt)
#pragma unroll
            for (int r = 0; r < 16; ++r) oacc[qb][dt][r] = 0.f;
    const int j_lo = smp ? 0 : (c < 8 ? 2 * (8 - c) : 0), j_hi = smp ? 17 : 18;
    f32x16 cbias;
    { const float bconst = tabh[256];
#pragma unroll
      for (int r = 0; r < 16; ++r) cbias[r] = bconst; }
#define ATT_DMA(jj, sl) do { const unsigned char* kp_ = kb_ + (size_t)(kblk0 + (jj)) * 32768 + lane * 16; const unsigned char* vp_ = vb_ + (size_t)(kblk0 + (jj)) * 32768 + lane * 16; \
        LAS unsigned char* d_ = ring + (sl) * 8192; \
        _Pragma("unroll") for (int kk = 0; kk < 4; ++kk) glds16_asm(kp_ + kk * 1024, d_ + kk * 1024, false); \
        _Pragma("unroll") for (int kk = 0; kk < 4; ++kk) glds16_asm(vp_ + kk * 1024, d_ + 4096 + kk * 1024, false); } while (0)
#define ATT_ZDMA(sl) do { int ln_ = lane; asm volatile("" : "+v"(ln_));     \
        const int tk_ = ln_ >> 3, ch_ = (ln_ & 7) ^ tk_; LAS unsigned char* d_ = ring + (sl) * 8192; \
        _Pragma("unroll") for (int p_ = 0; p_ < 8; ++p_) { const int tok_ = smp ? ((8 * p_ + tk_) & 15) : (8 * p_ + tk_); \
            glds16_asm(zbase + (size_t)tok_ * 2048 + ch_ * 16, d_ + p_ * 1024, false); } } while (0)
#define ATT_BODY(KF, VF, jj) do { const int kt = (jj) >> 1, half = (jj) & 1; \
        _Pragma("unroll") for (int qb = 0; qb < 2; ++qb) { \
            f32x16 sa; \
            if (kt <= 5) { sa = mfma32(KF[0], qf[qb][0], cbias); } \
            else { const LAS float* tp_ = tabh + (512 - 64 * kt - 32 * half + 32 * qb + l31 - 4 * hh + 128 - 27); f32x16 bi; \
                _Pragma("unroll") for (int r = 0; r < 16; ++r) bi[r] = tp_[27 - ((r & 3) + 8 * (r >> 2))]; \
                sa = mfma32(KF[0], qf[qb][0], bi); } \
            _Pragma("unroll") for (int kk = 1; kk < 4; ++kk) sa = mfma32(KF[kk], qf[qb][kk], sa); \
            float p[16]; \
            _Pragma("unroll") for (int r = 0; r < 16; ++r) p[r] = PROBE_NOEXP ? sa[r] : __builtin_amdgcn_exp2f(sa[r]); \
            if (smp && (jj) == 16) { \
                _Pragma("unroll") for (int r = 8; r < 16; ++r) p[r] = 0.f; \
            } \
            { typedef float f32x2_ __attribute__((ext_vector_type(2))); f32x2_ a2 = {p[0], p[1]}, b2 = {p[2], p[3]}; \
              _Pragma("unroll") for (int r = 4; r < 16; r += 4) { a2 += (f32x2_){p[r], p[r + 1]}; b2 += (f32x2_){p[r + 2], p[r + 3]}; } \
              a2 += b2; lsum[qb] += a2.x + a2.y; } \
            v4u w0, w1; w0.x = pk2(p[0], p[1]); w0.y = pk2(p[2], p[3]); w0.z = pk2(p[4], p[5]); w0.w = pk2(p[6], p[7]); w1.x = pk2(p[8], p[9]); w1.y = pk2(p[10], p[11]); w1.z = pk2(p[12], p[13]); w1.w = pk2(p[14], p[15]); \
            const bf16x8 pb0 = __builtin_bit_cast(bf16x8, w0), pb1 = __builtin_bit_cast(bf16x8, w1); \
            if (PROBE_NOPV) { asm volatile("" :: "v"(pb0), "v"(pb1)); } else { \
            _Pragma("unroll") for (int dt = 0; dt < 2; ++dt) { oacc[qb][dt] = mfma32(VF[dt * 2 + 0], pb0, oacc[qb][dt]); oacc[qb][dt] = mfma32(VF[dt * 2 + 1], pb1, oacc[qb][dt]); } } \
        } } while (0)
    int zsl = 0;
    const size_t m0u = smp ? (size_t)MP + s * 16 : (size_t)s * TP + c * 64;
    const unsigned char* zbase = (const unsigned char*)((const bf16*)(P.ws + WS_Z) + m0u * 1024 + 512 + h * 64);
    {
#ifdef PROBE_PREFIX
        const int nb = (P.flags & 16384) ? 2 : (j_hi - j_lo);
#else
        const int nb = j_hi - j_lo;
#endif
        const bool rot = (!smp) && (c >= 8); const int rsh = 8 - (c % 9) + 9;
#define ATT_J(i) (rot ? (2 * ((((i) >> 1) + rsh) % 9) + ((i) & 1)) : (j_lo + (i)))
        bf16x8 kf[4], vf[4];
#ifdef PROBE_PREFIX
        if (!(P.flags & 4)) {
#endif
        ATT_DMA(ATT_J(0), 0);
        if (1 < nb) ATT_DMA(ATT_J(1), 1);
#ifdef PROBE_PREFIX
        }
#endif
#pragma unroll
        for (int qb = 0; qb < 2; ++qb)
#pragma unroll
            for (int kk = 0; kk < 4; ++kk) asm volatile("" : "+v"(qf[qb][kk]));
        int sl = 0;
#pragma unroll 1
        for (int i = 0; i < nb; ++i) {
            if (i + 1 < nb) asm volatile("s_waitcnt vmcnt(8)" ::: "memory"); else asm volatile("s_waitcnt vmcnt(0)" ::: "memory");
            const LAS unsigned char* sp = ring + sl * 8192 + lane * 16;
#pragma unroll
            for (int kk = 0; kk < 4; ++kk) { kf[kk] = *(const LAS bf16x8*)(sp + kk * 1024); vf[kk] = *(const LAS bf16x8*)(sp + 4096 + kk * 1024); }
            asm volatile("s_waitcnt lgkmcnt(0)" ::: "memory");
#ifdef PROBE_PREFIX
            if (i + 2 < nb && !(P.flags & 4)) { const int j2 = ATT_J(i + 2); ATT_DMA(j2, sl); } else if (i + 2 == nb) { ATT_ZDMA(sl); zsl = sl; }
            const int j = ATT_J(i);
            if (!(P.flags & 8)) ATT_BODY(kf, vf, j);
#else
            if (i + 2 < nb) { const int j2 = ATT_J(i + 2); ATT_DMA(j2, sl); } else if (i + 2 == nb) { ATT_ZDMA(sl); zsl = sl; }
            const int j = ATT_J(i);
            ATT_BODY(kf, vf, j);
#endif
            sl ^= 1;
        }
#undef ATT_J
    }
#undef ATT_DMA
#undef ATT_BODY
    {
        const LAS unsigned char* zt = ring + zsl * 8192; LAS unsigned char* ot = ring + (zsl ^ 1) * 8192;
#pragma unroll
        for (int qb = 0; qb < 2; ++qb) {
            const float l = lsum[qb] + __shfl_xor(lsum[qb], 32); const float inv = __builtin_amdgcn_rcpf(l);
            const int tq = 32 * qb + l31;
#ifdef PROBE_PREFIX
            if (!(P.flags & 16))
#endif
#pragma unroll
            for (int dt = 0; dt < 2; ++dt)
#pragma unroll
                for (int rg = 0; rg < 4; ++rg) { const int cc = 4 * dt + rg; const int off = tq * 128 + ((cc ^ (tq & 7)) * 16) + 8 * hh;
                    const v2u zb = *(const LAS v2u*)(zt + off);
                    v2u o; o.x = pk2(oacc[qb][dt][4 * rg] * inv * siluf(bflo(zb.x)), oacc[qb][dt][4 * rg + 1] * inv * siluf(bfhi(zb.x)));
                    o.y = pk2(oacc[qb][dt][4 * rg + 2] * inv * siluf(bflo(zb.y)), oacc[qb][dt][4 * rg + 3] * inv * siluf(bfhi(zb.y)));
                    *(LAS v2u*)(ot + off) = o; }
        }
        bf16* mixb = (bf16*)(P.ws + WS_MIX) + m0u * 1024 + 512 + h * 64;
        const int tk = lane >> 3, ch = lane & 7;
#pragma unroll
        for (int p = 0; p < 8; ++p) { const int tok = 8 * p + tk;
            const v4u w = *(const LAS v4u*)(ot + tok * 128 + ((ch ^ (tok & 7)) * 16));
            if (!smp || tok < 16) *(v4u*)(mixb + (size_t)tok * 1024 + ch * 8) = w; }
        asm volatile("s_waitcnt lgkmcnt(0)" ::: "memory");
    }
}
constexpr int AG_R = 14, AG_D = 6;
__device__ __forceinline__ void attn_group(const Params& P, LAS unsigned char* lds, const LAS float* tabh, int s, int h, int c0, int wave, int lane) {
    const int pi = wave >> 1, qb = wave & 1, c = c0 + pi, l31 = lane & 31, hh = lane >> 5;
    const unsigned char* yscr = (const unsigned char*)P.out;
    const long kblk0 = (long)s * 256 + 2 * (c0 - 8);
    const unsigned char* src = yscr + (wave < 4 ? YO_KF : YO_VF) + (size_t)h * 4096 + (size_t)(wave & 3) * 1024 + lane * 16;
    LAS unsigned char* dstw = lds + (wave < 4 ? 0 : 4096) + (wave & 3) * 1024;
    const int pos_lo = (c0 < 8) ? 2 * (8 - c0) : 0;
    const bool fast = (c0 >= 8);
#ifdef PROBE_PREFIX
#define AG_BAR() do { asm volatile("" ::: "memory"); if (!(P.flags & 524288)) __builtin_amdgcn_s_barrier(); asm volatile("" ::: "memory"); } while (0)
#define AG_NODMA (P.flags & 262144)
#define AG_NOBODY (P.flags & 131072)
#else
#define AG_BAR() do { asm volatile("" ::: "memory"); __builtin_amdgcn_s_barrier(); asm volatile("" ::: "memory"); } while (0)
#define AG_NODMA 0
#define AG_NOBODY 0
#endif
    bf16x8 qf[4];
    { const unsigned char* qp = P.ws + WS_QF + ((size_t)(s * 256 + 2 * c + qb) * 8 + h) * 4096 + lane * 16;
#pragma unroll
      for (int kk = 0; kk < 4; ++kk) qf[kk] = *(const bf16x8*)(qp + kk * 1024);
#pragma unroll
      for (int kk = 0; kk < 4; ++kk) asm volatile("" : "+v"(qf[kk])); }
    f32x16 cbias;
    { const float bconst = tabh[256];
#pragma unroll
      for (int r = 0; r < 16; ++r) cbias[r] = bconst; }
    f32x16 oacc[2]; float lsum = 0.f;
#pragma unroll
    for (int dt = 0; dt < 2; ++dt)
#pragma unroll
        for (int r = 0; r < 16; ++r) oacc[dt][r] = 0.f;
#pragma unroll 1
    for (int p = 0; p <= 6 + AG_D; ++p) if (p >= pos_lo && !AG_NODMA) glds16_asm(src + (size_t)(kblk0 + p) * 32768, dstw + (p % AG_R) * 8192, false);
    if (fast) asm volatile("s_waitcnt vmcnt(6)" ::: "memory"); else asm volatile("s_waitcnt vmcnt(0)" ::: "memory");
    AG_BAR();
#pragma unroll 1
    for (int t = 0; t < 18; ++t) {
        { const int pn = t + 7 + AG_D; if (pn < 24 && pn >= pos_lo && !AG_NODMA) glds16_asm(src + (size_t)(kblk0 + pn) * 32768, dstw + (pn % AG_R) * 8192, false); }
        const int p = 2 * pi + t;
        if (p >= pos_lo && !AG_NOBODY) {
            const LAS unsigned char* sp = lds + (p % AG_R) * 8192 + lane * 16;
            bf16x8 kf[4], vf[4];
#pragma unroll
            for (int kk = 0; kk < 4; ++kk) { kf[kk] = *(const LAS bf16x8*)(sp + kk * 1024); vf[kk] = *(const LAS bf16x8*)(sp + 4096 + kk * 1024); }
            const int kt = t >> 1, half = t & 1;
            f32x16 sa;
            if (kt <= 5) sa = mfma32(kf[0], qf[0], cbias);
            else { const LAS float* tp_ = tabh + (512 - 64 * kt - 32 * half + 32 * qb + l31 - 4 * hh + 128 - 27); f32x16 bi;
#pragma unroll
                for (int r = 0; r < 16; ++r) bi[r] = tp_[27 - ((r & 3) + 8 * (r >> 2))];
                sa = mfma32(kf[0], qf[0], bi); }
#pragma unroll
            for (int kk = 1; kk < 4; ++kk) sa = mfma32(kf[kk], qf[kk], sa);
            float pr[16];
#pragma unroll
            for (int r = 0; r < 16; ++r) pr[r] = __builtin_amdgcn_exp2f(sa[r]);
            { typedef float f32x2_ __attribute__((ext_vector_type(2))); f32x2_ a2 = {pr[0], pr[1]}, b2 = {pr[2], pr[3]};
#pragma unroll
              for (int r = 4; r < 16; r += 4) { a2 += (f32x2_){pr[r], pr[r + 1]}; b2 += (f32x2_){pr[r + 2], pr[r + 3]}; }
              a2 += b2; lsum += a2.x + a2.y; }
            v4u w0, w1; w0.x = pk2(pr[0], pr[1]); w0.y = pk2(pr[2], pr[3]); w0.z = pk2(pr[4], pr[5]); w0.w = pk2(pr[6], pr[7]); w1.x = pk2(pr[8], pr[9]); w1.y = pk2(pr[10], pr[11]); w1.z = pk2(pr[12], pr[13]); w1.w = pk2(pr[14], pr[15]);
            const bf16x8 pb0 = __builtin_bit_cast(bf16x8, w0), pb1 = __builtin_bit_cast(bf16x8, w1);
#pragma unroll
            for (int dt = 0; dt < 2; ++dt) { oacc[dt] = mfma32(vf[dt * 2 + 0], pb0, oacc[dt]); oacc[dt] = mfma32(vf[dt * 2 + 1], pb1, oacc[dt]); }
        }
        asm volatile("s_waitcnt lgkmcnt(0)" ::: "memory");
        if (fast && t + 7 + AG_D < 24) asm volatile("s_waitcnt vmcnt(6)" ::: "memory"); else asm volatile("s_waitcnt vmcnt(0)" ::: "memory");
        AG_BAR();
    }
#undef AG_BAR
    {
        const float l = lsum + __shfl_xor(lsum, 32); const float inv = __builtin_amdgcn_rcpf(l);
        const size_t mrow = (size_t)s * TP + c * 64 + 32 * qb + l31;
        const bf16* Z = (const bf16*)(P.ws + WS_Z); bf16* MIX = (bf16*)(P.ws + WS_MIX);
#pragma unroll
        for (int dt = 0; dt < 2; ++dt)
#pragma unroll
            for (int rg = 0; rg < 4; ++rg) { const int d0 = 32 * dt + 8 * rg + 4 * hh; const size_t off = mrow * 1024 + 512 + h * 64 + d0;
                const v2u zb = *(const v2u*)(Z + off);
                v2u o; o.x = pk2(oacc[dt][4 * rg] * inv * siluf(bflo(zb.x)), oacc[dt][4 * rg + 1] * inv * siluf(bfhi(zb.x))); o.y = pk2(oacc[dt][4 * rg + 2] * inv * siluf(bflo(zb.y)), oacc[dt][4 * rg + 3] * inv * siluf(bfhi(zb.y)));
                *(v2u*)(MIX + off) = o; }
    }
}
template <int RT, class F>
__device__ __forceinline__ void sample_gemm_task(const bf16* A, const bf16* Bt, int K, int ct, int row0, int lane, F f) {
    const int l15 = lane & 15, q4 = lane >> 4;
    f32x4 acc[RT];
#pragma unroll
    for (int rt = 0; rt < RT; ++rt) acc[rt] = (f32x4){0.f, 0.f, 0.f, 0.f};
    const bf16* bp = Bt + (size_t)(16 * ct + l15) * K + 8 * q4;
    const bf16* ap = A + (size_t)(row0 + l15) * K + 8 * q4;
#pragma unroll 4
    for (int ks = 0; ks < K / 32; ++ks) { const bf16x8 b = *(const bf16x8*)(bp + 32 * ks);
#pragma unroll
        for (int rt = 0; rt < RT; ++rt) { const bf16x8 a = *(const bf16x8*)(ap + (size_t)(16 * rt) * K + 32 * ks); acc[rt] = mfma16(a, b, acc[rt]); } }
#pragma unroll
    for (int rt = 0; rt < RT; ++rt)
#pragma unroll
        for (int r = 0; r < 4; ++r) f(row0 + 16 * rt + 4 * q4 + r, 16 * ct + l15, acc[rt][r]);
}
struct SEpiProj { bf16* qkva; bf16* qkvb; bf16* z;
    __device__ __forceinline__ void operator()(int row, int n, float v) const { const size_t m = (size_t)MP + row; const bf16 b = (bf16)(pk2(v, 0.f) & 0xffffu);
        if (n < 1536) qkva[m * 1536 + n] = b; else if (n < 3072) qkvb[m * 1536 + (n - 1536)] = b; else z[m * 1024 + (n - 3072)] = b; } };
struct SEpiOut { const float* xs; bf16* h1b;
    __device__ __forceinline__ void operator()(int row, int n, float v) const { const size_t m = (size_t)MP + row; const float h = xs[(size_t)row * 1024 + n] + v; h1b[m * 1024 + n] = (bf16)(pk2(h, 0.f) & 0xffffu); } };
struct SEpiE { bf16* E; float* ssq;
    __device__ __forceinline__ void operator()(int row, int n, float v) const { const size_t m = (size_t)MP + row; E[m * 1024 + n] = (bf16)(pk2(v, 0.f) & 0xffffu);
        float s = v * v; s += __shfl_xor(s, 1); s += __shfl_xor(s, 2); s += __shfl_xor(s, 4); s += __shfl_xor(s, 8);
        if ((threadIdx.x & 15) == 0) atomicAdd(ssq + m, s); } };
struct SEpiGate { float* y; const bf16* h1b; const bf16* E; const float* ssq; const float* pg;
    __device__ __forceinline__ void operator()(int row, int n, float v) const { const size_t m = (size_t)MP + row; const float rstd = 1.0f / sqrtf(ssq[m] * (1.0f / 1024.0f) + 1e-6f);
        const float sg = __builtin_amdgcn_rcpf(1.0f + __expf(-v)); y[m * 1024 + n] = bf1(h1b[m * 1024 + n]) + sg * (bf1(E[m * 1024 + n]) * rstd * pg[n]); } };
__device__ __forceinline__ void gate_tile(const Params& P, int tile, int lane) {
    const int l15 = lane & 15, q4 = lane >> 4;
    const bf16* ap = (const bf16*)(P.ws + WS_XN) + (size_t)(16 * tile + l15) * 1024 + 8 * q4;
    const bf16* bp = (const bf16*)(P.ws + WS_WAB) + (size_t)l15 * 1024 + 8 * q4;
    f32x4 acc = {0.f, 0.f, 0.f, 0.f};
#pragma unroll 8
    for (int ks = 0; ks < 32; ++ks) acc = mfma16(*(const bf16x8*)(ap + 32 * ks), *(const bf16x8*)(bp + 32 * ks), acc);
    float* Gd = (float*)(P.ws + WS_G); float* Bd = (float*)(P.ws + WS_BETA);
    const int c = l15;
    const float al = (c < 8) ? -expf(P.a_log[c]) : 0.f, db = (c < 8) ? P.dt_bias[c] : 0.f;
#pragma unroll
    for (int r = 0; r < 4; ++r) { const size_t mrow = (size_t)16 * tile + 4 * q4 + r; const float v = acc[r];
        if (c < 8) { const float xx = v + db; const float sp = xx > 20.f ? xx : log1pf(expf(xx)); Gd[mrow * 8 + c] = al * sp; }
        else Bd[mrow * 8 + (c - 8)] = 1.0f / (1.0f + expf(-v)); }
}
__device__ __forceinline__ void phase4(const Params& P, int lane, int wave, int G) {
    const int gw = blockIdx.x * NWAVES + wave, NGW = G * NWAVES;
    const float* OA = (const float*)((const unsigned char*)P.out + YO_OA); const float* OAS = (const float*)(P.ws + WS_OAS);
    const bf16* Z = (const bf16*)(P.ws + WS_Z); bf16* MIX = (bf16*)(P.ws + WS_MIX);
    float gg[8];
#pragma unroll
    for (int i = 0; i < 8; ++i) gg[i] = P.gdn_g[(8 * lane + i) & 63];
    for (int m = gw; m < M; m += NGW) {
        const float* orow = m < MP ? OA + (size_t)m * 512 : OAS + (size_t)(m - MP) * 512;
        const f32x4 a = ((const f32x4*)orow)[2 * lane], b = ((const f32x4*)orow)[2 * lane + 1];
        float f[8] = {a[0], a[1], a[2], a[3], b[0], b[1], b[2], b[3]};
        float ss = 0.f;
#pragma unroll
        for (int i = 0; i < 8; ++i) ss += f[i] * f[i];
        ss += __shfl_xor(ss, 1); ss += __shfl_xor(ss, 2); ss += __shfl_xor(ss, 4);
        const float rstd = __builtin_amdgcn_rsqf(ss * (1.0f / 64.0f) + 1e-6f);
        const v4u zw = *(const v4u*)(Z + (size_t)m * 1024 + 8 * lane); float z[8]; unpack8(zw, z);
#pragma unroll
        for (int i = 0; i < 8; ++i) f[i] = f[i] * rstd * gg[i] * siluf(z[i]);
        *(v4u*)(MIX + (size_t)m * 1024 + 8 * lane) = packf8(f);
    }
}
constexpr int N_PHASES = 7;
__global__ void __launch_bounds__(NWAVES * 64, 2) fwd_kernel(Params P) {
    extern __shared__ __attribute__((aligned(16))) unsigned char lds_raw[];
    LAS unsigned char* lds = (LAS unsigned char*)lds_raw;
    volatile LAS unsigned* MISC = (volatile LAS unsigned*)(lds + MISC_OFF);
    const int G = gridDim.x;
#define PHASE_IDS int tid = threadIdx.x; asm volatile("" : "+v"(tid)); const int lane = tid & 63, wave = __builtin_amdgcn_readfirstlane(tid >> 6); (void)lane; (void)wave
    { PHASE_IDS;
    for (int u = tid; u < (LDS_BYTES - LDSCTL_OFF) / 4; u += NWAVES * 64) ((LAS unsigned*)(lds + LDSCTL_OFF))[u] = 0u; }
    __syncthreads();
    unsigned char* ws = P.ws;
    const int lo = P.ph_lo, hi = P.ph_hi;
    const bool multi = (hi - lo) > 1;
    XcdBarrier bar; bar.bar = (unsigned*)(ws + WS_CTL) + CW_BAR; bar.x = 0; bar.st = nullptr;
    if (multi) bar = xcd_barrier_post((unsigned*)(ws + WS_CTL) + CW_BAR, MISC + 8);
#ifndef PROBE_REP
#define PROBE_REP -1
#endif
#define IN(k) (lo <= (k) && (k) < hi)
#define REP(k) _Pragma("unroll") for (int rep_ = 0; rep_ < ((PROBE_REP == (k)) ? 2 : 1); ++rep_)
#define SEAM(k) do { if (IN(k) && IN((k) + 1)) xcd_barrier(bar); } while (0)
    if (IN(0)) REP(0) { PHASE_IDS; phase0(P, lds, tid, lane, wave, G); __syncthreads(); }
    SEAM(0);
    if (IN(1)) REP(1) { PHASE_IDS;
        pg8::Gemm g{(const pg8::bf16_t*)(ws + WS_XN), (const pg8::bf16_t*)(ws + WS_WIN), MP, 4096, 1024}; pg8::StaticOrder S;
#ifdef PROBE_PREFIX
        S.init((P.flags & 1048576) ? MP / 4 : MP, 4096, G, (int)blockIdx.x);
#else
        S.init(MP, 4096, G, (int)blockIdx.x);
#endif
        pg8::EpiProj E{(pg8::bf16_t*)(ws + WS_QKVA), (pg8::bf16_t*)(ws + WS_QKVB), (pg8::bf16_t*)(ws + WS_Z)};
        pg8::gemm_phase<pg8::EpiProj, pg8::StaticOrder, PG8_ALIGN, PG8_SP2>(lds, g, S, E);
        for (int tl = (int)blockIdx.x * NWAVES + wave; tl < M / 16; tl += G * NWAVES) gate_tile(P, tl, lane);
        for (int ct = blockIdx.x; ct < 256; ct += G)
            sample_gemm_task<2>((const bf16*)(ws + WS_XN) + (size_t)MP * 1024, (const bf16*)(ws + WS_WIN), 1024, ct, 32 * wave, lane, SEpiProj{(bf16*)(ws + WS_QKVA), (bf16*)(ws + WS_QKVB), (bf16*)(ws + WS_Z)});
    }
    SEAM(1);
    if (IN(2)) REP(2) { PHASE_IDS;
        if (!(P.flags & 32)) REP(20) { gdn_prep_all(P, lds, tid, lane, wave, G);
        __syncthreads(); }
        if (!(P.flags & 64)) REP(21) for (int it = (G - 1 - (int)blockIdx.x); it < NCU + NBS * 8; it += G) bprep_item(P, lds, it, tid, lane, wave);
        conv_state_out(P, tid, G);
    }
    SEAM(2);
    if (IN(3)) REP(3) { PHASE_IDS;
        const int NSC = 64;
        if ((int)blockIdx.x < NSC && !(P.flags & 1)) {
            { const int pr = (int)blockIdx.x * 2 + (wave >> 2); scan_chain(P, true, pr >> 3, pr & 7, wave & 3, lane); }
            asm volatile("s_waitcnt vmcnt(0)" ::: "memory"); __syncthreads();
            {
                const int pr = (int)blockIdx.x * 2 + (tid >> 8), sp = pr >> 3, hp_ = pr & 7, t = (tid >> 4) & 15, part = tid & 15;
                const size_t row = (size_t)sp * 16 + t;
                const f32x4 o4 = *(const f32x4*)((const float*)(ws + WS_OAS) + row * 512 + hp_ * 64 + 4 * part);
                float ss = (o4[0] * o4[0] + o4[1] * o4[1]) + (o4[2] * o4[2] + o4[3] * o4[3]);
                ss += __shfl_xor(ss, 1); ss += __shfl_xor(ss, 2); ss += __shfl_xor(ss, 4); ss += __shfl_xor(ss, 8);
                const float rstd = __builtin_amdgcn_rsqf(ss * (1.0f / 64.0f) + 1e-6f);
                const size_t mo = ((size_t)MP + row) * 1024 + hp_ * 64 + 4 * part;
                const v2u zb = *(const v2u*)((const bf16*)(ws + WS_Z) + mo);
                const f32x4 g4 = *(const f32x4*)(P.gdn_g + 4 * part);
                v2u o; o.x = pk2(o4[0] * rstd * g4[0] * siluf(bflo(zb.x)), o4[1] * rstd * g4[1] * siluf(bfhi(zb.x))); o.y = pk2(o4[2] * rstd * g4[2] * siluf(bflo(zb.y)), o4[3] * rstd * g4[3] * siluf(bfhi(zb.y)));
                *(v2u*)((bf16*)(ws + WS_MIX) + mo) = o;
            }
            __syncthreads();
            REP(30) { scan_prompt_wg(P, lds, (int)blockIdx.x >> 3, (int)blockIdx.x & 7, wave, lane); __syncthreads(); }
            __syncthreads();
        }
        attn_setup(P, lds, tid);
#ifdef PROBE_PREFIX
        if (P.flags & 32768) {
            f32x4 acc = {0.f, 0.f, 0.f, 0.f}; bf16x8 a = {1, 2, 3, 4, 5, 6, 7, 8}, b = {1, 1, 1, 1, 1, 1, 1, 1};
            for (int i = 0; i < 20000; ++i) acc = mfma16(a, b, acc);
            if (acc[0] == 123.456f) ((float*)(ws + WS_OAS))[tid] = acc[0];
        }
        if (P.flags & 65536) {
            float x = (float)tid * 1e-9f;
            for (int i = 0; i < 200000; ++i) x = __builtin_fmaf(x, 0.999f, 1e-7f);
            if (x == 123.456f) ((float*)(ws + WS_OAS))[tid] = x;
        }
#endif
        if (!(P.flags & 2)) REP(31) {
            unsigned* ctr = (unsigned*)(ws + WS_CTL) + CW_ATT + (rep_ ? 64 * 16 : 0);
            volatile LAS unsigned* tk = (volatile LAS unsigned*)(lds + TAB_OFF + 8 * TAB_LD * 4 + 64);
            unsigned nxt = 0;
            if (tid == 0) { tk[0] = __hip_atomic_fetch_add(ctr, 1u, __ATOMIC_RELAXED, __HIP_MEMORY_SCOPE_AGENT); nxt = __hip_atomic_fetch_add(ctr, 1u, __ATOMIC_RELAXED, __HIP_MEMORY_SCOPE_AGENT); }
            for (;;) {
                __syncthreads();
                const unsigned b = tk[0];
                __syncthreads();
                if (b >= 2064u) break;
#ifdef PROBE_PREFIX
                if (!(P.flags & 128))
#endif
                {
                if (b >= 16u) { const unsigned g = b - 16u; const int sq = (int)(g >> 8), h = (int)((g >> 5) & 7), c0 = 4 * (int)(g & 31);
                    attn_group(P, lds, (const LAS float*)(lds + TAB_OFF) + h * TAB_LD, sq, h, c0, wave, lane); }
                else attn_unit(P, (const LAS float*)(lds + TAB_OFF) + wave * TAB_LD, lds + wave * 16384, 1024 + (int)b, wave, lane);
                }
                if (tid == 0) { tk[0] = nxt; nxt = __hip_atomic_fetch_add(ctr, 1u, __ATOMIC_RELAXED, __HIP_MEMORY_SCOPE_AGENT); }
            }
        }
    }
    SEAM(3);
    if (IN(5)) { PHASE_IDS;
        for (int pm = blockIdx.x; pm < MP / 256; pm += G) {
            int n4 = 4; asm volatile("" : "+s"(n4));
            const pg8::PanelOrder S{pm, n4};
            { pg8::Gemm g{(const pg8::bf16_t*)(ws + WS_MIX), (const pg8::bf16_t*)(ws + WS_WOUT), MP, 1024, 1024};
              pg8::EpiOutB E{P.x_p, (pg8::bf16_t*)(ws + WS_H1B)};
              pg8::gemm_phase<pg8::EpiOutB, pg8::PanelOrder, PG8_ALIGN, PG8_SP2>(lds, g, S, E); }
            { int k256 = 256; asm volatile("" : "+s"(k256));
              pg8::Gemm g{(const pg8::bf16_t*)(ws + WS_PB), (const pg8::bf16_t*)(ws + WS_WPLE), MP, 1024, k256};
              pg8::EpiE E{(pg8::bf16_t*)(ws + WS_E), (float*)(ws + WS_SSQ)};
              pg8::gemm_phase<pg8::EpiE, pg8::PanelOrder, PG8_ALIGN, PG8_SP2>(lds, g, S, E); }
            asm volatile("s_waitcnt vmcnt(0)" ::: "memory"); __syncthreads();
            if (tid == 0) { __builtin_amdgcn_fence(__ATOMIC_ACQUIRE, "agent"); asm volatile("s_waitcnt vmcnt(0)" ::: "memory"); }
            __syncthreads();
            { pg8::Gemm g{(const pg8::bf16_t*)(ws + WS_H1B), (const pg8::bf16_t*)(ws + WS_WGATE), MP, 1024, 1024};
              pg8::EpiGateB E{P.out + O_Y, (const pg8::bf16_t*)(ws + WS_H1B), (const pg8::bf16_t*)(ws + WS_E), (const float*)(ws + WS_SSQ), P.ple_g};
              pg8::gemm_phase<pg8::EpiGateB, pg8::PanelOrder, PG8_ALIGN, PG8_SP2>(lds, g, S, E); }
        }
        if (wave < 4) for (int tk = blockIdx.x; tk < 256; tk += G) {
            sample_gemm_task<1>((const bf16*)(ws + WS_MIX) + (size_t)MP * 1024, (const bf16*)(ws + WS_WOUT), 1024, tk & 63, 64 * (tk >> 6) + 16 * wave, lane, SEpiOut{P.x_s, (bf16*)(ws + WS_H1B)});
            sample_gemm_task<1>((const bf16*)(ws + WS_PB) + (size_t)MP * 256, (const bf16*)(ws + WS_WPLE), 256, tk & 63, 64 * (tk >> 6) + 16 * wave, lane, SEpiE{(bf16*)(ws + WS_E), (float*)(ws + WS_SSQ)}); }
    }
    SEAM(5);
    if (IN(6)) { PHASE_IDS;
        if (wave < 4) for (int tk = blockIdx.x; tk < 256; tk += G)
            sample_gemm_task<1>((const bf16*)(ws + WS_H1B) + (size_t)MP * 1024, (const bf16*)(ws + WS_WGATE), 1024, tk & 63, 64 * (tk >> 6) + 16 * wave, lane, SEpiGate{P.out + O_Y, (const bf16*)(ws + WS_H1B), (const bf16*)(ws + WS_E), (const float*)(ws + WS_SSQ), P.ple_g});
    }
#undef IN
#undef SEAM
}

extern "C" void kernel_launch(void* const* d_in, const int* in_sizes, int n_in, void* d_out, int out_size, void* d_ws, size_t ws_size, hipStream_t stream) {
    static int grid = 0;
    if (grid == 0) {
        if (n_in != 21 || (size_t)out_size != O_END || ws_size < WS_END) { fprintf(stderr, "kernel_launch: unexpected shapes: n_in %d out %d ws %zu (need %zu); nothing launched\n", n_in, out_size, ws_size, (size_t)WS_END); grid = -1; return; }
        int dev = 0, cus = 0, per_cu = 0;
        if (hipGetDevice(&dev) != hipSuccess || hipDeviceGetAttribute(&cus, hipDeviceAttributeMultiprocessorCount, dev) != hipSuccess) { grid = -1; return; }
        if (hipFuncSetAttribute((const void*)fwd_kernel, hipFuncAttributeMaxDynamicSharedMemorySize, LDS_BYTES) != hipSuccess) { fprintf(stderr, "kernel_launch: hipFuncSetAttribute failed\n"); grid = -1; return; }
        if (hipOccupancyMaxActiveBlocksPerMultiprocessor(&per_cu, (const void*)fwd_kernel, NWAVES * 64, LDS_BYTES) != hipSuccess || per_cu < 1) { fprintf(stderr, "kernel_launch: occupancy query says %d blocks per CU\n", per_cu); }
        (void)hipGetLastError();
        grid = cus;
        if (grid < 128) { fprintf(stderr, "kernel_launch: %d CUs: too few\n", grid); grid = -1; return; }
    }
    if (grid < 0) return;
    if (hipMemsetAsync((char*)d_ws + WS_CTL, 0, CTL_ZERO_BYTES, stream) != hipSuccess) { fprintf(stderr, "kernel_launch: memset failed\n"); return; }
    Params p{};
    const float** pin = (const float**)&p;
    for (int i = 0; i < 21; ++i) pin[i] = (const float*)d_in[i];
    p.out = (float*)d_out; p.ws = (unsigned char*)d_ws;
#if MK_N_LAUNCHES == 1
#ifdef PROBE_PREFIX
    { p.ph_lo = 0; p.ph_hi = PROBE_PREFIX;
#ifdef PROBE_FLAGS
      p.flags = PROBE_FLAGS;
#endif
      void* a0[] = {&p}; (void)hipLaunchCooperativeKernel((const void*)fwd_kernel, dim3(grid), dim3(NWAVES * 64), a0, LDS_BYTES, stream);
      (void)hipMemsetAsync((char*)d_ws + WS_CTL, 0, CTL_ZERO_BYTES, stream); }
#endif
    p.ph_lo = 0; p.ph_hi = N_PHASES; p.flags = 0;
    void* args[] = {&p};
    hipError_t e = hipLaunchCooperativeKernel((const void*)fwd_kernel, dim3(grid), dim3(NWAVES * 64), args, LDS_BYTES, stream);
    if (e != hipSuccess) fprintf(stderr, "kernel_launch: cooperative launch failed: %s (grid %d)\n", hipGetErrorString(e), grid);
#else
    for (int k = 0; k < N_PHASES; ++k) { p.ph_lo = k; p.ph_hi = k + 1;
        hipLaunchKernelGGL(fwd_kernel, dim3(grid), dim3(NWAVES * 64), LDS_BYTES, stream, p);
        const hipError_t le = hipPeekAtLastError(); if (le != hipSuccess) { fprintf(stderr, "kernel_launch: launch %d failed: %s\n", k, hipGetErrorName(le)); break; } }
#endif
}
```

Measured before the change: 1.653 ms.

## Coalesce GEMM epilogue stores via LDS exchange and reorder fused phases

GEMM epilogues for projection, output, PLE and gate now shuffle accumulator fragments through a per-wave LDS exchange area, so each lane writes contiguous row segments and global stores coalesce better. Phase 5 is restructured so groups of four blocks share an M-panel and wait on a per-group counter before the gate GEMM. Side work in phases 1 and 5 is split by block class before or after the main GEMM to stagger it. It also triple-buffers the RMSNorm row loads in phase 0, double-buffers a GDN prep scratch area, and raises unroll factors. In exchange it costs extra LDS traffic and a new spin-wait dependency between blocks.

```diff
diff --git a/kernel.hip b/kernel.hip
--- a/kernel.hip
+++ b/kernel.hip
@@ -36,41 +36,54 @@
 __device__ __forceinline__ unsigned cvt_pk_bf16_v(float lo, float hi) { const f32x2c v = {lo, hi}; const bf16x2c b = __builtin_convertvector(v, bf16x2c); return __builtin_bit_cast(unsigned, b); }
 __device__ __forceinline__ unsigned cvt_pk_bf16(float lo, float hi) { unsigned r; asm volatile("v_cvt_pk_bf16_f32 %0, %1, %2" : "=v"(r) : "v"(lo), "v"(hi)); return r; }
 typedef unsigned u32x2 __attribute__((ext_vector_type(2)));
+constexpr int XCHG_WAVE_BYTES = 2304, XCHG_OFF = 131584;
+__device__ __forceinline__ u32x4 xchg_bf16(PG8_LAS unsigned char* xl, int fr, int fq, int l, u32x4 w) {
+    *(PG8_LAS u32x4*)(xl + fr * 80 + fq * 16) = w;
+    return *(const PG8_LAS u32x4*)(xl + (l >> 2) * 80 + (l & 3) * 16);
+}
+__device__ __forceinline__ void xchg_f32(PG8_LAS unsigned char* xl, int fr, int fq, int l, const f32x4 v0, const f32x4 v1, f32x4& o0, f32x4& o1) {
+    *(PG8_LAS f32x4*)(xl + fr * 144 + fq * 32) = v0; *(PG8_LAS f32x4*)(xl + fr * 144 + fq * 32 + 16) = v1;
+    o0 = *(const PG8_LAS f32x4*)(xl + (l >> 3) * 144 + (l & 7) * 16); o1 = *(const PG8_LAS f32x4*)(xl + ((l >> 3) + 8) * 144 + (l & 7) * 16);
+}
+typedef unsigned u32x2 __attribute__((ext_vector_type(2)));
 struct EpiProj {
     static constexpr bool PERM = true, AFTER_DRAIN = false;
-    bf16_t* qkva; bf16_t* qkvb; bf16_t* z;
+    bf16_t* qkva; bf16_t* qkvb; bf16_t* z; PG8_LAS unsigned char* xl0;
     __device__ __forceinline__ void operator()(const f32x4 (&acc)[2][2][4][2], const Unit& u_, int wr, int wc, int fr, int fq) const {
         Unit u = u_; asm volatile("" : "+s"(u.pm), "+s"(u.pn));
         bf16_t* base; int ldc, colt;
         if (u.pn < 6) { base = qkva; ldc = 1536; colt = u.pn * 256; }
         else if (u.pn < 12) { base = qkvb; ldc = 1536; colt = (u.pn - 6) * 256; }
         else { base = z; ldc = 1024; colt = (u.pn - 12) * 256; }
-        const int row0 = u.pm * BM + wr * 64 + fr; const int col0 = colt + wc * 32 + 8 * fq;
+        const int l = fq * 16 + fr; PG8_LAS unsigned char* xl = xl0 + (wr * 4 + wc) * XCHG_WAVE_BYTES;
+        const int rowb = u.pm * BM + wr * 64 + (l >> 2); const int colb = colt + wc * 32 + 8 * (l & 3);
 #pragma unroll
         for (int ai = 0; ai < 2; ++ai)
 #pragma unroll
-            for (int m = 0; m < 4; ++m) { bf16_t* rowp = base + (size_t)(row0 + ai * HALF + m * 16) * ldc + col0;
+            for (int m = 0; m < 4; ++m) { bf16_t* rowp = base + (size_t)(rowb + ai * HALF + m * 16) * ldc + colb;
 #pragma unroll
                 for (int bj = 0; bj < 2; ++bj) { const f32x4 v0 = acc[ai][bj][m][0], v1 = acc[ai][bj][m][1];
                     u32x4 w; w.x = cvt_pk_bf16(v0[0], v0[1]); w.y = cvt_pk_bf16(v0[2], v0[3]); w.z = cvt_pk_bf16(v1[0], v1[1]); w.w = cvt_pk_bf16(v1[2], v1[3]);
-                    *(u32x4*)(rowp + bj * HALF) = w; } }
+                    *(u32x4*)(rowp + bj * HALF) = xchg_bf16(xl, fr, fq, l, w); } }
     }
 };
 struct EpiE {
     static constexpr bool PERM = true, AFTER_DRAIN = false;
-    bf16_t* E; float* ssq;
+    bf16_t* E; float* ssq; PG8_LAS unsigned char* xl0;
     __device__ __forceinline__ void operator()(const f32x4 (&acc)[2][2][4][2], const Unit& u_, int wr, int wc, int fr, int fq) const {
         Unit u = u_; asm volatile("" : "+s"(u.pm), "+s"(u.pn));
-        const int row0 = u.pm * BM + wr * 64 + fr; const int col0 = u.pn * BM + wc * 32 + 8 * fq;
+        const int l = fq * 16 + fr; PG8_LAS unsigned char* xl = xl0 + (wr * 4 + wc) * XCHG_WAVE_BYTES;
+        const int row0 = u.pm * BM + wr * 64 + fr;
+        const int rowb = u.pm * BM + wr * 64 + (l >> 2); const int colb = u.pn * BM + wc * 32 + 8 * (l & 3);
 #pragma unroll
         for (int ai = 0; ai < 2; ++ai)
 #pragma unroll
-            for (int m = 0; m < 4; ++m) { const int row = row0 + ai * HALF + m * 16; bf16_t* rowp = E + (size_t)row * 1024 + col0; float s = 0.f;
+            for (int m = 0; m < 4; ++m) { const int row = row0 + ai * HALF + m * 16; bf16_t* rowp = E + (size_t)(rowb + ai * HALF + m * 16) * 1024 + colb; float s = 0.f;
 #pragma unroll
                 for (int bj = 0; bj < 2; ++bj) { const f32x4 v0 = acc[ai][bj][m][0], v1 = acc[ai][bj][m][1];
                     s += (v0[0] * v0[0] + v0[1] * v0[1]) + (v0[2] * v0[2] + v0[3] * v0[3]) + (v1[0] * v1[0] + v1[1] * v1[1]) + (v1[2] * v1[2] + v1[3] * v1[3]);
                     u32x4 w; w.x = cvt_pk_bf16(v0[0], v0[1]); w.y = cvt_pk_bf16(v0[2], v0[3]); w.z = cvt_pk_bf16(v1[0], v1[1]); w.w = cvt_pk_bf16(v1[2], v1[3]);
-                    *(u32x4*)(rowp + bj * HALF) = w; }
+                    *(u32x4*)(rowp + bj * HALF) = xchg_bf16(xl, fr, fq, l, w); }
                 s += __shfl_xor(s, 16); s += __shfl_xor(s, 32);
                 if (fq == 0) atomicAdd(ssq + row, s);
                 asm volatile("" ::: "memory"); }
@@ -126,55 +139,74 @@
                 if (m & 1) asm volatile("" ::: "memory"); }
     }
 };
-struct PanelOrder { int pm, n;
-    __device__ __forceinline__ bool next(int i, Unit& u) const { if (i >= n) return false; u.pm = pm; u.pn = i; return true; }
+struct PanelOrder { int pm, n, first, dpm, dpn;
+    __device__ __forceinline__ bool next(int i, Unit& u) const { if (i >= n) return false; u.pm = pm + i * dpm; u.pn = first + i * dpn; return true; }
     __device__ __forceinline__ void a_ready(const Unit&) const {}
     __device__ __forceinline__ void done(const Unit&) const {} };
 struct EpiOutB {
     static constexpr bool PERM = true, AFTER_DRAIN = false;
-    const float* xp; bf16_t* h1b;
+    const float* xp; bf16_t* h1b; PG8_LAS unsigned char* xl0;
     __device__ __forceinline__ void operator()(const f32x4 (&acc)[2][2][4][2], const Unit& u_, int wr, int wc, int fr, int fq) const {
         Unit u = u_; asm volatile("" : "+s"(u.pm), "+s"(u.pn));
-        const int row0 = u.pm * BM + wr * 64 + fr; const int col0 = u.pn * BM + wc * 32 + 8 * fq;
-#pragma unroll
-        for (int ai = 0; ai < 2; ++ai)
-#pragma unroll
-            for (int m = 0; m < 4; ++m) { const size_t off = (size_t)(row0 + ai * HALF + m * 16) * 1024 + col0;
-#pragma unroll
-                for (int bj = 0; bj < 2; ++bj) { const f32x4 x0 = *(const f32x4*)(xp + off + bj * HALF), x1 = *(const f32x4*)(xp + off + bj * HALF + 4);
-                    const f32x4 v0 = acc[ai][bj][m][0] + x0, v1 = acc[ai][bj][m][1] + x1;
-                    u32x4 w; w.x = cvt_pk_bf16(v0[0], v0[1]); w.y = cvt_pk_bf16(v0[2], v0[3]); w.z = cvt_pk_bf16(v1[0], v1[1]); w.w = cvt_pk_bf16(v1[2], v1[3]);
-                    *(u32x4*)(h1b + off + bj * HALF) = w; }
-                if (m & 1) asm volatile("" ::: "memory"); }
+        const int l = fq * 16 + fr; PG8_LAS unsigned char* xl = xl0 + (wr * 4 + wc) * XCHG_WAVE_BYTES;
+        const int rowb = u.pm * BM + wr * 64 + (l >> 3); const int colb = u.pn * BM + wc * 32 + 4 * (l & 7);
+#pragma unroll
+        for (int ai = 0; ai < 2; ++ai) {
+            f32x4 xr[4][2][2];
+#pragma unroll
+            for (int m = 0; m < 4; ++m)
+#pragma unroll
+                for (int bj = 0; bj < 2; ++bj)
+#pragma unroll
+                    for (int t = 0; t < 2; ++t) xr[m][bj][t] = *(const f32x4*)(xp + (size_t)(rowb + ai * HALF + m * 16 + 8 * t) * 1024 + colb + bj * HALF);
+            asm volatile("" ::: "memory");
+#pragma unroll
+            for (int m = 0; m < 4; ++m)
+#pragma unroll
+                for (int bj = 0; bj < 2; ++bj) { f32x4 o[2]; xchg_f32(xl, fr, fq, l, acc[ai][bj][m][0], acc[ai][bj][m][1], o[0], o[1]);
+#pragma unroll
+                    for (int t = 0; t < 2; ++t) { const f32x4 v = o[t] + xr[m][bj][t]; u32x2 w; w.x = cvt_pk_bf16_v(v[0], v[1]); w.y = cvt_pk_bf16_v(v[2], v[3]);
+                        *(u32x2*)(h1b + (size_t)(rowb + ai * HALF + m * 16 + 8 * t) * 1024 + colb + bj * HALF) = w; } }
+            asm volatile("" ::: "memory");
+        }
     }
 };
 struct EpiGateB {
     static constexpr bool PERM = true, AFTER_DRAIN = false;
-    float* y; const bf16_t* h1b; const bf16_t* E; const float* ssq; const float* pg;
+    float* y; const bf16_t* h1b; const bf16_t* E; const float* ssq; const float* pg; PG8_LAS unsigned char* xl0;
     __device__ __forceinline__ void operator()(const f32x4 (&acc)[2][2][4][2], const Unit& u_, int wr, int wc, int fr, int fq) const {
         Unit u = u_; asm volatile("" : "+s"(u.pm), "+s"(u.pn));
-        const int row0 = u.pm * BM + wr * 64 + fr; const int col0 = u.pn * BM + wc * 32 + 8 * fq;
-        f32x4 g4[2][2];
-#pragma unroll
-        for (int bj = 0; bj < 2; ++bj)
-#pragma unroll
-            for (int n = 0; n < 2; ++n) g4[bj][n] = *(const f32x4*)(pg + col0 + bj * HALF + 4 * n);
-#pragma unroll
-        for (int ai = 0; ai < 2; ++ai)
-#pragma unroll
-            for (int m = 0; m < 4; ++m) { const int row = row0 + ai * HALF + m * 16; const size_t off = (size_t)row * 1024 + col0;
-                const float rstd = __builtin_amdgcn_rsqf(ssq[row] * (1.0f / 1024.0f) + 1e-6f);
-#pragma unroll
-                for (int bj = 0; bj < 2; ++bj) { const u32x4 hb = *(const u32x4*)(h1b + off + bj * HALF), eb = *(const u32x4*)(E + off + bj * HALF);
-                    const unsigned hw[4] = {hb.x, hb.y, hb.z, hb.w}, ew[4] = {eb.x, eb.y, eb.z, eb.w};
-                    f32x4 o[2];
-#pragma unroll
-                    for (int i = 0; i < 8; ++i) { const float h = (i & 1) ? __uint_as_float(hw[i >> 1] & 0xffff0000u) : __uint_as_float(hw[i >> 1] << 16);
-                        const float ee = (i & 1) ? __uint_as_float(ew[i >> 1] & 0xffff0000u) : __uint_as_float(ew[i >> 1] << 16);
-                        const float a = acc[ai][bj][m][i >> 2][i & 3]; const float sg = __builtin_amdgcn_rcpf(1.0f + __expf(-a));
-                        o[i >> 2][i & 3] = h + sg * (ee * rstd * g4[bj][i >> 2][i & 3]); }
-                    *(f32x4*)(y + off + bj * HALF) = o[0]; *(f32x4*)(y + off + bj * HALF + 4) = o[1]; }
-                if (m & 1) asm volatile("" ::: "memory"); }
+        const int l = fq * 16 + fr; PG8_LAS unsigned char* xl = xl0 + (wr * 4 + wc) * XCHG_WAVE_BYTES;
+        const int rowb = u.pm * BM + wr * 64 + (l >> 3); const int colb = u.pn * BM + wc * 32 + 4 * (l & 7);
+        f32x4 g4[2];
+#pragma unroll
+        for (int bj = 0; bj < 2; ++bj) g4[bj] = *(const f32x4*)(pg + colb + bj * HALF);
+#pragma unroll
+        for (int am = 0; am < 4; ++am) { const int ai = am >> 1, m0 = (am & 1) * 2;
+            u32x2 hb[2][2][2], eb[2][2][2]; float sq[2][2];
+#pragma unroll
+            for (int m = 0; m < 2; ++m)
+#pragma unroll
+                for (int t = 0; t < 2; ++t) { const int row = rowb + ai * HALF + (m0 + m) * 16 + 8 * t; const size_t off = (size_t)row * 1024 + colb; sq[m][t] = ssq[row];
+#pragma unroll
+                    for (int bj = 0; bj < 2; ++bj) { hb[m][bj][t] = *(const u32x2*)(h1b + off + bj * HALF); eb[m][bj][t] = *(const u32x2*)(E + off + bj * HALF); } }
+            asm volatile("" ::: "memory");
+#pragma unroll
+            for (int m = 0; m < 2; ++m) {
+                const float rstd[2] = {__builtin_amdgcn_rsqf(sq[m][0] * (1.0f / 1024.0f) + 1e-6f), __builtin_amdgcn_rsqf(sq[m][1] * (1.0f / 1024.0f) + 1e-6f)};
+#pragma unroll
+                for (int bj = 0; bj < 2; ++bj) { f32x4 a[2]; xchg_f32(xl, fr, fq, l, acc[ai][bj][m0 + m][0], acc[ai][bj][m0 + m][1], a[0], a[1]);
+#pragma unroll
+                    for (int t = 0; t < 2; ++t) { const unsigned hw[2] = {hb[m][bj][t].x, hb[m][bj][t].y}, ew[2] = {eb[m][bj][t].x, eb[m][bj][t].y};
+                        f32x4 o;
+#pragma unroll
+                        for (int i = 0; i < 4; ++i) { const float h = (i & 1) ? __uint_as_float(hw[i >> 1] & 0xffff0000u) : __uint_as_float(hw[i >> 1] << 16);
+                            const float ee = (i & 1) ? __uint_as_float(ew[i >> 1] & 0xffff0000u) : __uint_as_float(ew[i >> 1] << 16);
+                            const float sg = __builtin_amdgcn_rcpf(1.0f + __expf(-a[t][i]));
+                            o[i] = h + sg * (ee * rstd[t] * g4[bj][i]); }
+                        *(f32x4*)(y + (size_t)(rowb + ai * HALF + (m0 + m) * 16 + 8 * t) * 1024 + colb + bj * HALF) = o; } } }
+            asm volatile("" ::: "memory");
+        }
     }
 };
 template <class Epi, class Sched, bool ALIGN_EPI = false, bool SP2 = false>
@@ -323,7 +355,7 @@
 constexpr size_t WS_KFS = 958 * MiB, WS_VFS = 968 * MiB, WS_QFS = 978 * MiB, WS_OAS = 979 * MiB, WS_END = 980 * MiB;
 constexpr size_t WS_MIX = WS_QKVA, WS_H1B = WS_QKVB, WS_XN = WS_OPS, WS_E = WS_OPS;
 constexpr size_t YO_KF = 0, YO_VF = 64 * MiB, YO_OA = 128 * MiB;
-constexpr int CW_BAR = 4096, CW_ATT = 8192, CW_BP = 12288;
+constexpr int CW_BAR = 4096, CW_ATT = 8192, CW_QD = 10240  , CW_BP = 12288;
 constexpr int OPS_UNIT = 40960, OPS_W = 0, OPS_KT = 8192, OPS_QD = 16384, OPS_QK = 24576, OPS_U = 32768;
 constexpr int RING_BYTES = 131072, LDSCTL_OFF = RING_BYTES, MISC_OFF = LDSCTL_OFF + 320, LDS_BYTES = 163840;
 
@@ -469,23 +501,22 @@
 #pragma unroll
     for (int j = 0; j < 4; ++j) lg[j] = ((const f32x4*)P.ln_g)[64 * j + lane];
     bf16* XN = (bf16*)(ws + WS_XN);
-    f32x4 vnx[4];
-    if (gw < M) { const float* xr0 = gw < MP ? P.x_p + (size_t)gw * 1024 : P.x_s + (size_t)(gw - MP) * 1024;
-#pragma unroll
-        for (int j = 0; j < 4; ++j) vnx[j] = ((const f32x4*)xr0)[64 * j + lane]; }
-    for (int m = gw; m < M; m += NGW) {
-        f32x4 v[4]; float ss = 0.f;
-#pragma unroll
-        for (int j = 0; j < 4; ++j) { v[j] = vnx[j]; ss += (v[j][0] * v[j][0] + v[j][1] * v[j][1]) + (v[j][2] * v[j][2] + v[j][3] * v[j][3]); }
-        { const int mn = m + NGW; if (mn < M) { const float* xrn = mn < MP ? P.x_p + (size_t)mn * 1024 : P.x_s + (size_t)(mn - MP) * 1024;
-#pragma unroll
-            for (int j = 0; j < 4; ++j) vnx[j] = ((const f32x4*)xrn)[64 * j + lane]; } }
-        ss = wave_sum(ss);
-        const float rstd = 1.0f / sqrtf(ss * (1.0f / 1024.0f) + 1e-6f);
-        v2u* o8 = (v2u*)(XN + (size_t)m * 1024) + lane;
-#pragma unroll
-        for (int j = 0; j < 4; ++j) { v[j] = v[j] * rstd * lg[j]; v2u o; o.x = pk2(v[j][0], v[j][1]); o.y = pk2(v[j][2], v[j][3]); o8[64 * j] = o; }
-    }
+    f32x4 rb0[4], rb1[4], rb2[4];
+#define P0_LOADROW(buf, mm) do { const int m_ = (mm); if (m_ < M) { const float* xr_ = m_ < MP ? P.x_p + (size_t)m_ * 1024 : P.x_s + (size_t)(m_ - MP) * 1024; \
+        _Pragma("unroll") for (int j = 0; j < 4; ++j) buf[j] = ((const f32x4*)xr_)[64 * j + lane]; } } while (0)
+#define P0_DOROW(buf, mm) do { const int m_ = (mm); if (m_ < M) { float ss = 0.f; \
+        _Pragma("unroll") for (int j = 0; j < 4; ++j) ss += (buf[j][0] * buf[j][0] + buf[j][1] * buf[j][1]) + (buf[j][2] * buf[j][2] + buf[j][3] * buf[j][3]); \
+        ss = wave_sum(ss); const float rstd = __builtin_amdgcn_rsqf(ss * (1.0f / 1024.0f) + 1e-6f); \
+        v2u* o8 = (v2u*)(XN + (size_t)m_ * 1024) + lane; \
+        _Pragma("unroll") for (int j = 0; j < 4; ++j) { const f32x4 v_ = buf[j] * rstd * lg[j]; v2u o; o.x = pk2(v_[0], v_[1]); o.y = pk2(v_[2], v_[3]); o8[64 * j] = o; } } } while (0)
+    P0_LOADROW(rb0, gw); P0_LOADROW(rb1, gw + NGW); P0_LOADROW(rb2, gw + 2 * NGW);
+    for (int m = gw; m < M; m += 3 * NGW) {
+        P0_DOROW(rb0, m);           P0_LOADROW(rb0, m + 3 * NGW);
+        P0_DOROW(rb1, m + NGW);     P0_LOADROW(rb1, m + 4 * NGW);
+        P0_DOROW(rb2, m + 2 * NGW); P0_LOADROW(rb2, m + 5 * NGW);
+    }
+#undef P0_LOADROW
+#undef P0_DOROW
     bf16* PB = (bf16*)(ws + WS_PB);
     for (int m0 = gw; m0 < M; m0 += 4 * NGW) {
         f32x4 pv[4];
@@ -497,7 +528,7 @@
     float* ssq = (float*)(ws + WS_SSQ);
     for (int i = blockIdx.x * 512 + tid; i < M; i += G * 512) ssq[i] = 0.f;
 }
-constexpr int QB_OFF = 0, KB_OFF = 9216, VB_OFF = 18432, XQK_OFF = 27648, XW_OFF = 27648, RAW_OFF = 27648  , LM_OFF = 36864, SC_OFF = 54272, DI_OFF = 55552, CW_OFF = 59648, HEAD_LDS = 62720;
+constexpr int QB_OFF = 0, KB_OFF = 9216, VB_OFF = 18432, XQK_OFF = 27648, XW_OFF = 27648, RAW_OFF = 27648  , LM_OFF = 36864, SC_OFF = 54272, DI_OFF = 55552, CW_OFF = 59648, SC2_OFF = 62720  , HEAD_LDS = 64000;
 struct GdnItem { int cu, s, c, L, m0; bool smp; };
 __device__ __forceinline__ GdnItem gdn_item(int item) { GdnItem I; I.cu = item >> 2; I.smp = I.cu >= 1024; I.s = I.smp ? I.cu - 1024 : I.cu >> 7; I.c = I.smp ? 0 : I.cu & 127; I.L = I.smp ? 16 : 64; I.m0 = I.smp ? MP + I.s * 16 : I.s * TP + I.c * 64; return I; }
 __device__ __forceinline__ void split4(f32x4 x, f32x4& hi, f32x4& lo) {
@@ -507,7 +538,8 @@
 __device__ __forceinline__ void gdn_prep_all(const Params& P, LAS unsigned char* lds, int tid, int lane, int wave, int G) {
     const int hh = wave >> 2, tih = tid & 255, wq = wave & 3;
     LAS unsigned char* hb = lds + hh * HEAD_LDS;
-    LAS float* sc = (LAS float*)(hb + SC_OFF);
+    LAS float* const scb0 = (LAS float*)(hb + SC_OFF); LAS float* const scb1 = (LAS float*)(hb + SC2_OFF);
+    int par = 0;
     const float* Gd = (const float*)(P.ws + WS_G); const float* Bd = (const float*)(P.ws + WS_BETA); float* GT = (float*)(P.ws + WS_GT);
     const bf16* QKVA = (const bf16*)(P.ws + WS_QKVA);
     const int t1 = tih >> 2, cg = tih & 3;
@@ -515,18 +547,24 @@
     int cw_hp = -1;
     const f32x4 z4 = {0.f, 0.f, 0.f, 0.f};
 #define GDN_PREFETCH(itemv) do { const GdnItem J = gdn_item(itemv); const int hJ = 2 * ((itemv) & 3) + hh; \
+        if (wq == 0) { gpre = 0.f; bpre = 0.f; if (lane < J.L) { gpre = Gd[(size_t)(J.m0 + lane) * 8 + hJ]; bpre = Bd[(size_t)(J.m0 + lane) * 8 + hJ]; } }     \
         _Pragma("unroll") for (int k = 0; k < 7; ++k) { const int q = tih + 256 * k, rr = q / 24, pc = q - rr * 24, r = rr - 3, col = (pc >> 3) * 512 + hJ * 64 + (pc & 7) * 8; \
             v4u w = {0u, 0u, 0u, 0u}; \
             if (q < 1608 && r < J.L) { \
                 if (r >= 0 || (!J.smp && J.c > 0)) w = *(const v4u*)(QKVA + (size_t)((long)J.m0 + r) * 1536 + col); \
                 else if (J.smp) { const float* sp = P.state_conv + ((size_t)J.s * 3 + rr) * 1536 + col; const f32x4 a = ((const f32x4*)sp)[0], b = ((const f32x4*)sp)[1]; \
                     w.x = pk2(a[0], a[1]); w.y = pk2(a[2], a[3]); w.z = pk2(b[0], b[1]); w.w = pk2(b[2], b[3]); } } \
-            pre[k] = w; } \
-        if (wq == 0) { gpre = 0.f; bpre = 0.f; if (lane < J.L) { gpre = Gd[(size_t)(J.m0 + lane) * 8 + hJ]; bpre = Bd[(size_t)(J.m0 + lane) * 8 + hJ]; } } } while (0)
-    if ((int)blockIdx.x < NCU * 4) GDN_PREFETCH((int)blockIdx.x);
+            pre[k] = w; } } while (0)
+#define GDN_GATES(scd, itemv) do { const GdnItem Jg = gdn_item(itemv); const int hg = 2 * ((itemv) & 3) + hh; LAS float* sd_ = (scd); float v = gpre; \
+        _Pragma("unroll") for (int off = 1; off < 64; off <<= 1) { const float o = __shfl_up(v, off); if (lane >= off) v += o; } \
+        const float glast = __shfl(v, 63); const float eg = __expf(v); \
+        sd_[lane] = v; sd_[64 + lane] = bpre; sd_[128 + lane] = eg; sd_[192 + lane] = __expf(glast - v); sd_[256 + lane] = bpre * eg; \
+        if (lane == 0) GT[Jg.cu * 8 + hg] = __expf(glast); } while (0)
+    if ((int)blockIdx.x < NCU * 4) { GDN_PREFETCH((int)blockIdx.x); if (wq == 0) GDN_GATES(scb0, (int)blockIdx.x); }
 #pragma unroll 1
     for (int item = blockIdx.x; item < NCU * 4; item += G) {
         const GdnItem I = gdn_item(item); const int hp = item & 3, h = 2 * hp + hh;
+        LAS float* const sc = par ? scb1 : scb0;
         if (hp != cw_hp) {
             __syncthreads();
             for (int idx = tih; idx < 768; idx += 256) { const int j = idx / 192, cc = idx % 192; ((LAS float*)(hb + CW_OFF))[idx] = P.conv_w[j * 1536 + (cc >> 6) * 512 + h * 64 + (cc & 63)]; }
@@ -536,15 +574,6 @@
 #pragma unroll
         for (int k = 0; k < 7; ++k) { const int q = tih + 256 * k; if (q < 1608) *(LAS v4u*)(hb + RAW_OFF + q * 16) = pre[k]; }
         __syncthreads();
-        if (wq == 0) {
-            const int t = lane; float v = gpre;
-#pragma unroll
-            for (int off = 1; off < 64; off <<= 1) { const float o = __shfl_up(v, off); if (lane >= off) v += o; }
-            const float glast = __shfl(v, 63);
-            const float eg = expf(v);
-            sc[t] = v; sc[64 + t] = bpre; sc[128 + t] = eg; sc[192 + t] = expf(glast - v); sc[256 + t] = bpre * eg;
-            if (t == 0) GT[I.cu * 8 + h] = expf(glast);
-        }
 #ifdef PROBE_PREFIX
         if (!(P.flags & 256))
 #endif
@@ -635,9 +664,10 @@
             }
 #pragma unroll
             for (int i = 0; i < 16; ++i) *(LAS float*)(hb + DI_OFF + ((b * 16 + i) * 16 + c) * 4) = d[i];
+            if (item + G < NCU * 4) GDN_GATES(par ? scb0 : scb1, item + G);
         } else {
             const int i = lane & 15, q4 = lane >> 4, kind = wq - 1;
-#pragma unroll 1
+#pragma unroll 4
             for (int fr = 0; fr < 8; ++fr) {
                 const int rho = fr >> 1, s2 = fr & 1, row = 16 * rho + i;
                 v4u o; unsigned char* dst; int frp = fr;
@@ -710,8 +740,14 @@
                 *(v4u*)(ops + OPS_W + (fr * 64 + lane) * 16) = o; }
         }
         __syncthreads();
-    }
+        par ^= 1;
+    }
+#undef GDN_GATES
 #undef GDN_PREFETCH
+}
+__device__ __forceinline__ v4u xchg8x8(LAS unsigned char* xs, int lane, v4u w) {
+    *(LAS v4u*)(xs + (lane >> 3) * 144 + (lane & 7) * 16) = w;
+    return *(const LAS v4u*)(xs + (lane & 7) * 144 + (lane >> 3) * 16);
 }
 __device__ __forceinline__ void bprep_item(const Params& P, LAS unsigned char* lds, int item, int tid, int lane, int wave) {
     int mode, s, c = 0, pi = 0;
@@ -725,7 +761,9 @@
     if (mode == 0) { kvblk = (size_t)(m >> 5); qblk = kvblk; kdst = yscr + YO_KF; vdst = yscr + YO_VF; qdst = P.ws + WS_QF; }
     else if (mode == 1) { kvblk = (size_t)s * 18 + 16 + (tl >> 5); qblk = (size_t)s * 2 + (tl >> 5); kdst = P.ws + WS_KFS; vdst = P.ws + WS_VFS; qdst = P.ws + WS_QFS; }
     else { kvblk = (size_t)s * 18 + 2 * pi + (tl >> 5); kdst = P.ws + WS_KFS; vdst = P.ws + WS_VFS; }
-    const size_t piece = (size_t)kk * 1024 + (size_t)(hh2 * 32 + l31) * 16;
+    const int pp = lane >> 3, tp = lane & 7;
+    const size_t piece = (size_t)(pp >> 1) * 1024 + (size_t)((pp & 1) * 32 + ((8 * wave + tp) & 31)) * 16;
+    LAS unsigned char* xs = lds + 81920 + wave * 1152;
     float qg[8], kg[8];
 #pragma unroll
     for (int i = 0; i < 8; ++i) { qg[i] = P.qn_g[8 * part + i]; kg[i] = P.kn_g[8 * part + i]; }
@@ -749,7 +787,7 @@
                 float rstd = __builtin_amdgcn_rsqf(ss * (1.0f / 64.0f) + 1e-6f);
 #pragma unroll
                 for (int i = 0; i < 8; ++i) f[i] = f[i] * (rstd * 0.18033688011f) * qg[i];
-                *(v4u*)(qdst + (qblk * 8 + h) * 4096 + piece) = packf8(f);
+                *(v4u*)(qdst + (qblk * 8 + h) * 4096 + piece) = xchg8x8(xs, lane, packf8(f));
                 unpack8(wk_[hi], f); ss = 0.f;
 #pragma unroll
                 for (int i = 0; i < 8; ++i) ss += f[i] * f[i];
@@ -758,7 +796,7 @@
 #pragma unroll
                 for (int i = 0; i < 8; ++i) f[i] = f[i] * rstd * kg[i];
             } else { f[0] = ck_[hi][0][0]; f[1] = ck_[hi][0][1]; f[2] = ck_[hi][0][2]; f[3] = ck_[hi][0][3]; f[4] = ck_[hi][1][0]; f[5] = ck_[hi][1][1]; f[6] = ck_[hi][1][2]; f[7] = ck_[hi][1][3]; }
-            *(v4u*)(kdst + (kvblk * 8 + h) * 4096 + piece) = packf8(f);
+            *(v4u*)(kdst + (kvblk * 8 + h) * 4096 + piece) = xchg8x8(xs, lane, packf8(f));
             {
                 float* ko = nullptr;
                 if (mode == 0) { const int ts = c * 64 + tl; if (ts >= TP - 512) ko = P.out + O_KP + (((size_t)s * 512 + (ts - (TP - 512))) * 8 + h) * 64 + 8 * part; }
@@ -929,18 +967,28 @@
             for (int tau = 0; tau < 4; ++tau) uc[tau] = (n + 2 < NST) ? (Ug + (size_t)(n + 2) * (step_stride / 8))[tau * 64] : (v2u){0u, 0u};
             const LAS bf16x8* Wf = (const LAS bf16x8*)(ops + OPS_W) + lane; const LAS bf16x8* KT = (const LAS bf16x8*)(ops + OPS_KT) + lane;
             const LAS bf16x8* QD = (const LAS bf16x8*)(ops + OPS_QD) + lane; const LAS bf16x8* QK = (const LAS bf16x8*)(ops + OPS_QK) + lane;
+            bf16x8 wv[8], qdv[8], qkv[6], ktv[8];
+#pragma unroll
+            for (int i = 0; i < 8; ++i) wv[i] = Wf[i * 64];
+#pragma unroll
+            for (int i = 0; i < 8; ++i) qdv[i] = QD[i * 64];
+#pragma unroll
+            for (int i = 0; i < 6; ++i) qkv[i] = QK[i * 64];
+#pragma unroll
+            for (int i = 0; i < 8; ++i) ktv[i] = KT[i * 64];
+            __builtin_amdgcn_sched_barrier(0);
             bf16x8 Sb[2]; Sb[0] = pack8(S[0], S[1]); Sb[1] = pack8(S[2], S[3]);
             f32x4 vn[4];
 #pragma unroll
-            for (int tau = 0; tau < 4; ++tau) { f32x4 av = {0.f, 0.f, 0.f, 0.f}; av = mfma16(Wf[(2 * tau) * 64], Sb[0], av); av = mfma16(Wf[(2 * tau + 1) * 64], Sb[1], av);
+            for (int tau = 0; tau < 4; ++tau) { f32x4 av = {0.f, 0.f, 0.f, 0.f}; av = mfma16(wv[2 * tau], Sb[0], av); av = mfma16(wv[2 * tau + 1], Sb[1], av);
                 const f32x4 u = {bflo(ua[tau].x), bfhi(ua[tau].x), bflo(ua[tau].y), bfhi(ua[tau].y)}; vn[tau] = u - av; }
             bf16x8 Vb[2]; Vb[0] = pack8(vn[0], vn[1]); Vb[1] = pack8(vn[2], vn[3]);
             f32x4 ao[4];
 #pragma unroll
-            for (int tau = 0; tau < 4; ++tau) { f32x4 a = {0.f, 0.f, 0.f, 0.f}; a = mfma16(QD[(2 * tau) * 64], Sb[0], a); a = mfma16(QD[(2 * tau + 1) * 64], Sb[1], a);
-                a = mfma16(QK[((tau < 2) ? tau : 2 * tau - 2) * 64], Vb[0], a); if (tau >= 2) a = mfma16(QK[(2 * tau - 1) * 64], Vb[1], a); ao[tau] = a; }
-#pragma unroll
-            for (int tau = 0; tau < 4; ++tau) { f32x4 a = S[tau] * gt; a = mfma16(KT[(2 * tau) * 64], Vb[0], a); a = mfma16(KT[(2 * tau + 1) * 64], Vb[1], a); S[tau] = a; }
+            for (int tau = 0; tau < 4; ++tau) { f32x4 a = {0.f, 0.f, 0.f, 0.f}; a = mfma16(qdv[2 * tau], Sb[0], a); a = mfma16(qdv[2 * tau + 1], Sb[1], a);
+                a = mfma16(qkv[(tau < 2) ? tau : 2 * tau - 2], Vb[0], a); if (tau >= 2) a = mfma16(qkv[2 * tau - 1], Vb[1], a); ao[tau] = a; }
+#pragma unroll
+            for (int tau = 0; tau < 4; ++tau) { f32x4 a = S[tau] * gt; a = mfma16(ktv[2 * tau], Vb[0], a); a = mfma16(ktv[2 * tau + 1], Vb[1], a); S[tau] = a; }
             LAS unsigned char* ot = lds + ((n & 1) ? OT_B : OT_A) + e * 2;
 #pragma unroll
             for (int tau = 0; tau < 4; ++tau)
@@ -1153,7 +1201,7 @@
         for (int r = 0; r < 16; ++r) oacc[dt][r] = 0.f;
 #pragma unroll 1
     for (int p = 0; p <= 6 + AG_D; ++p) if (p >= pos_lo && !AG_NODMA) glds16_asm(src + (size_t)(kblk0 + p) * 32768, dstw + (p % AG_R) * 8192, false);
-    if (fast) asm volatile("s_waitcnt vmcnt(6)" ::: "memory"); else asm volatile("s_waitcnt vmcnt(0)" ::: "memory");
+    asm volatile("s_waitcnt vmcnt(6)" ::: "memory"); (void)fast;
     AG_BAR();
 #pragma unroll 1
     for (int t = 0; t < 18; ++t) {
@@ -1186,21 +1234,30 @@
             for (int dt = 0; dt < 2; ++dt) { oacc[dt] = mfma32(vf[dt * 2 + 0], pb0, oacc[dt]); oacc[dt] = mfma32(vf[dt * 2 + 1], pb1, oacc[dt]); }
         }
         asm volatile("s_waitcnt lgkmcnt(0)" ::: "memory");
-        if (fast && t + 7 + AG_D < 24) asm volatile("s_waitcnt vmcnt(6)" ::: "memory"); else asm volatile("s_waitcnt vmcnt(0)" ::: "memory");
+        if (t + 7 + AG_D < 24) asm volatile("s_waitcnt vmcnt(6)" ::: "memory"); else asm volatile("s_waitcnt vmcnt(0)" ::: "memory");
         AG_BAR();
     }
 #undef AG_BAR
     {
         const float l = lsum + __shfl_xor(lsum, 32); const float inv = __builtin_amdgcn_rcpf(l);
-        const size_t mrow = (size_t)s * TP + c * 64 + 32 * qb + l31;
-        const bf16* Z = (const bf16*)(P.ws + WS_Z); bf16* MIX = (bf16*)(P.ws + WS_MIX);
+        const size_t mrow0 = (size_t)s * TP + c * 64 + 32 * qb;
+        const bf16* Z = (const bf16*)(P.ws + WS_Z) + mrow0 * 1024 + 512 + h * 64; bf16* MIX = (bf16*)(P.ws + WS_MIX) + mrow0 * 1024 + 512 + h * 64;
+        const int rr = lane >> 3, pc = lane & 7;
+        v4u zb[4];
+#pragma unroll
+        for (int ps = 0; ps < 4; ++ps) zb[ps] = *(const v4u*)(Z + (size_t)(8 * ps + rr) * 1024 + 8 * pc);
+        LAS unsigned char* st = lds + wave * 14336;
 #pragma unroll
         for (int dt = 0; dt < 2; ++dt)
 #pragma unroll
-            for (int rg = 0; rg < 4; ++rg) { const int d0 = 32 * dt + 8 * rg + 4 * hh; const size_t off = mrow * 1024 + 512 + h * 64 + d0;
-                const v2u zb = *(const v2u*)(Z + off);
-                v2u o; o.x = pk2(oacc[dt][4 * rg] * inv * siluf(bflo(zb.x)), oacc[dt][4 * rg + 1] * inv * siluf(bfhi(zb.x))); o.y = pk2(oacc[dt][4 * rg + 2] * inv * siluf(bflo(zb.y)), oacc[dt][4 * rg + 3] * inv * siluf(bfhi(zb.y)));
-                *(v2u*)(MIX + off) = o; }
+            for (int rg = 0; rg < 4; ++rg) { const f32x4 o = {oacc[dt][4 * rg] * inv, oacc[dt][4 * rg + 1] * inv, oacc[dt][4 * rg + 2] * inv, oacc[dt][4 * rg + 3] * inv};
+                *(LAS f32x4*)(st + l31 * 272 + (32 * dt + 8 * rg + 4 * hh) * 4) = o; }
+#pragma unroll
+        for (int ps = 0; ps < 4; ++ps) { const int row = 8 * ps + rr;
+            const f32x4 a = *(const LAS f32x4*)(st + row * 272 + pc * 32), b = *(const LAS f32x4*)(st + row * 272 + pc * 32 + 16);
+            float z[8]; unpack8(zb[ps], z);
+            float f[8] = {a[0] * siluf(z[0]), a[1] * siluf(z[1]), a[2] * siluf(z[2]), a[3] * siluf(z[3]), b[0] * siluf(z[4]), b[1] * siluf(z[5]), b[2] * siluf(z[6]), b[3] * siluf(z[7])};
+            *(v4u*)(MIX + (size_t)row * 1024 + 8 * pc) = packf8(f); }
     }
 }
 template <int RT, class F>
@@ -1211,7 +1268,7 @@
     for (int rt = 0; rt < RT; ++rt) acc[rt] = (f32x4){0.f, 0.f, 0.f, 0.f};
     const bf16* bp = Bt + (size_t)(16 * ct + l15) * K + 8 * q4;
     const bf16* ap = A + (size_t)(row0 + l15) * K + 8 * q4;
-#pragma unroll 4
+#pragma unroll 8
     for (int ks = 0; ks < K / 32; ++ks) { const bf16x8 b = *(const bf16x8*)(bp + 32 * ks);
 #pragma unroll
         for (int rt = 0; rt < RT; ++rt) { const bf16x8 a = *(const bf16x8*)(ap + (size_t)(16 * rt) * K + 32 * ks); acc[rt] = mfma16(a, b, acc[rt]); } }
@@ -1237,7 +1294,7 @@
     const bf16* ap = (const bf16*)(P.ws + WS_XN) + (size_t)(16 * tile + l15) * 1024 + 8 * q4;
     const bf16* bp = (const bf16*)(P.ws + WS_WAB) + (size_t)l15 * 1024 + 8 * q4;
     f32x4 acc = {0.f, 0.f, 0.f, 0.f};
-#pragma unroll 8
+#pragma unroll 16
     for (int ks = 0; ks < 32; ++ks) acc = mfma16(*(const bf16x8*)(ap + 32 * ks), *(const bf16x8*)(bp + 32 * ks), acc);
     float* Gd = (float*)(P.ws + WS_G); float* Bd = (float*)(P.ws + WS_BETA);
     const int c = l15;
@@ -1292,18 +1349,27 @@
 #define SEAM(k) do { if (IN(k) && IN((k) + 1)) xcd_barrier(bar); } while (0)
     if (IN(0)) REP(0) { PHASE_IDS; phase0(P, lds, tid, lane, wave, G); __syncthreads(); }
     SEAM(0);
-    if (IN(1)) REP(1) { PHASE_IDS;
-        pg8::Gemm g{(const pg8::bf16_t*)(ws + WS_XN), (const pg8::bf16_t*)(ws + WS_WIN), MP, 4096, 1024}; pg8::StaticOrder S;
+    if (IN(1)) REP(1) {
+        int cls = (int)blockIdx.x & 3; asm volatile("" : "+s"(cls));
+#pragma unroll 1
+        for (int st = 0; st < 3; ++st) {
+            if (st == 1) {
+                pg8::Gemm g{(const pg8::bf16_t*)(ws + WS_XN), (const pg8::bf16_t*)(ws + WS_WIN), MP, 4096, 1024}; pg8::StaticOrder S;
 #ifdef PROBE_PREFIX
-        S.init((P.flags & 1048576) ? MP / 4 : MP, 4096, G, (int)blockIdx.x);
+                S.init((P.flags & 1048576) ? MP / 4 : MP, 4096, G, (int)blockIdx.x);
 #else
-        S.init(MP, 4096, G, (int)blockIdx.x);
-#endif
-        pg8::EpiProj E{(pg8::bf16_t*)(ws + WS_QKVA), (pg8::bf16_t*)(ws + WS_QKVB), (pg8::bf16_t*)(ws + WS_Z)};
-        pg8::gemm_phase<pg8::EpiProj, pg8::StaticOrder, PG8_ALIGN, PG8_SP2>(lds, g, S, E);
-        for (int tl = (int)blockIdx.x * NWAVES + wave; tl < M / 16; tl += G * NWAVES) gate_tile(P, tl, lane);
-        for (int ct = blockIdx.x; ct < 256; ct += G)
-            sample_gemm_task<2>((const bf16*)(ws + WS_XN) + (size_t)MP * 1024, (const bf16*)(ws + WS_WIN), 1024, ct, 32 * wave, lane, SEpiProj{(bf16*)(ws + WS_QKVA), (bf16*)(ws + WS_QKVB), (bf16*)(ws + WS_Z)});
+                S.init(MP, 4096, G, (int)blockIdx.x);
+#endif
+                pg8::EpiProj E{(pg8::bf16_t*)(ws + WS_QKVA), (pg8::bf16_t*)(ws + WS_QKVB), (pg8::bf16_t*)(ws + WS_Z), lds + pg8::XCHG_OFF};
+                pg8::gemm_phase<pg8::EpiProj, pg8::StaticOrder, PG8_ALIGN, PG8_SP2>(lds, g, S, E);
+            } else { PHASE_IDS;
+                const int mask = (st == 0) ? cls : 3 - cls;
+                if (mask & 1) for (int tl = (int)blockIdx.x * NWAVES + wave; tl < M / 16; tl += G * NWAVES) gate_tile(P, tl, lane);
+                if (mask & 2) for (int ct = blockIdx.x; ct < 256; ct += G)
+                    sample_gemm_task<2>((const bf16*)(ws + WS_XN) + (size_t)MP * 1024, (const bf16*)(ws + WS_WIN), 1024, ct, 32 * wave, lane, SEpiProj{(bf16*)(ws + WS_QKVA), (bf16*)(ws + WS_QKVB), (bf16*)(ws + WS_Z)});
+                __syncthreads();
+            }
+        }
     }
     SEAM(1);
     if (IN(2)) REP(2) { PHASE_IDS;
@@ -1372,26 +1438,44 @@
     }
     SEAM(3);
     if (IN(5)) { PHASE_IDS;
-        for (int pm = blockIdx.x; pm < MP / 256; pm += G) {
-            int n4 = 4; asm volatile("" : "+s"(n4));
-            const pg8::PanelOrder S{pm, n4};
-            { pg8::Gemm g{(const pg8::bf16_t*)(ws + WS_MIX), (const pg8::bf16_t*)(ws + WS_WOUT), MP, 1024, 1024};
-              pg8::EpiOutB E{P.x_p, (pg8::bf16_t*)(ws + WS_H1B)};
-              pg8::gemm_phase<pg8::EpiOutB, pg8::PanelOrder, PG8_ALIGN, PG8_SP2>(lds, g, S, E); }
-            { int k256 = 256; asm volatile("" : "+s"(k256));
-              pg8::Gemm g{(const pg8::bf16_t*)(ws + WS_PB), (const pg8::bf16_t*)(ws + WS_WPLE), MP, 1024, k256};
-              pg8::EpiE E{(pg8::bf16_t*)(ws + WS_E), (float*)(ws + WS_SSQ)};
-              pg8::gemm_phase<pg8::EpiE, pg8::PanelOrder, PG8_ALIGN, PG8_SP2>(lds, g, S, E); }
-            asm volatile("s_waitcnt vmcnt(0)" ::: "memory"); __syncthreads();
-            if (tid == 0) { __builtin_amdgcn_fence(__ATOMIC_ACQUIRE, "agent"); asm volatile("s_waitcnt vmcnt(0)" ::: "memory"); }
-            __syncthreads();
-            { pg8::Gemm g{(const pg8::bf16_t*)(ws + WS_H1B), (const pg8::bf16_t*)(ws + WS_WGATE), MP, 1024, 1024};
-              pg8::EpiGateB E{P.out + O_Y, (const pg8::bf16_t*)(ws + WS_H1B), (const pg8::bf16_t*)(ws + WS_E), (const float*)(ws + WS_SSQ), P.ple_g};
-              pg8::gemm_phase<pg8::EpiGateB, pg8::PanelOrder, PG8_ALIGN, PG8_SP2>(lds, g, S, E); }
-        }
-        if (wave < 4) for (int tk = blockIdx.x; tk < 256; tk += G) {
-            sample_gemm_task<1>((const bf16*)(ws + WS_MIX) + (size_t)MP * 1024, (const bf16*)(ws + WS_WOUT), 1024, tk & 63, 64 * (tk >> 6) + 16 * wave, lane, SEpiOut{P.x_s, (bf16*)(ws + WS_H1B)});
-            sample_gemm_task<1>((const bf16*)(ws + WS_PB) + (size_t)MP * 256, (const bf16*)(ws + WS_WPLE), 256, tk & 63, 64 * (tk >> 6) + 16 * wave, lane, SEpiE{(bf16*)(ws + WS_E), (float*)(ws + WS_SSQ)}); }
+        const int QN = (G % 32 == 0) ? 4 : 1, nq = G / QN;
+        int myq, myj; if (QN == 4) { const int x = (int)blockIdx.x & 7, l = (int)blockIdx.x >> 3; myq = x * (G / 32) + (l >> 2); myj = l & 3; } else { myq = blockIdx.x; myj = 0; }
+        unsigned epi5 = 0;
+        int cls5 = (int)blockIdx.x & 3; asm volatile("" : "+s"(cls5));
+#pragma unroll 1
+        for (int st5 = 0; st5 < 3; ++st5) {
+            if (st5 == 1) {
+            for (int grp = myq; grp < MP / 256 / QN; grp += nq) {
+                int n4 = 4; asm volatile("" : "+s"(n4));
+                const int pm0 = grp * QN, j0 = myj, dpm = QN == 4 ? 1 : 0, dpn = QN == 4 ? 0 : 1;
+                const pg8::PanelOrder S{pm0, n4, j0, dpm, dpn};
+                { pg8::Gemm g{(const pg8::bf16_t*)(ws + WS_MIX), (const pg8::bf16_t*)(ws + WS_WOUT), MP, 1024, 1024};
+                  pg8::EpiOutB E{P.x_p, (pg8::bf16_t*)(ws + WS_H1B), lds + pg8::XCHG_OFF};
+                  pg8::gemm_phase<pg8::EpiOutB, pg8::PanelOrder, PG8_ALIGN, PG8_SP2>(lds, g, S, E); }
+                { int k256 = 256; asm volatile("" : "+s"(k256));
+                  pg8::Gemm g{(const pg8::bf16_t*)(ws + WS_PB), (const pg8::bf16_t*)(ws + WS_WPLE), MP, 1024, k256};
+                  pg8::EpiE E{(pg8::bf16_t*)(ws + WS_E), (float*)(ws + WS_SSQ), lds + pg8::XCHG_OFF};
+                  pg8::gemm_phase<pg8::EpiE, pg8::PanelOrder, PG8_ALIGN, PG8_SP2>(lds, g, S, E); }
+                asm volatile("s_waitcnt vmcnt(0)" ::: "memory"); __syncthreads();
+                if (tid == 0) {
+                    ++epi5;
+                    if (QN == 4) { unsigned* qc = (unsigned*)(ws + WS_CTL) + CW_QD + 32 * myq; unsigned* bar = (unsigned*)(ws + WS_CTL) + CW_BAR;
+                        __builtin_amdgcn_fence(__ATOMIC_RELEASE, "agent"); asm volatile("s_waitcnt vmcnt(0)" ::: "memory");
+                        (void)xb_add(qc, 1u);
+                        XB_SPIN(xb_ld(qc) < 4u * epi5, bar); }
+                    __builtin_amdgcn_fence(__ATOMIC_ACQUIRE, "agent"); asm volatile("s_waitcnt vmcnt(0)" ::: "memory"); }
+                __syncthreads();
+                { pg8::Gemm g{(const pg8::bf16_t*)(ws + WS_H1B), (const pg8::bf16_t*)(ws + WS_WGATE), MP, 1024, 1024};
+                  pg8::EpiGateB E{P.out + O_Y, (const pg8::bf16_t*)(ws + WS_H1B), (const pg8::bf16_t*)(ws + WS_E), (const float*)(ws + WS_SSQ), P.ple_g, lds + pg8::XCHG_OFF};
+                  pg8::gemm_phase<pg8::EpiGateB, pg8::PanelOrder, PG8_ALIGN, PG8_SP2>(lds, g, S, E); }
+            }
+            } else { const int mask5 = (st5 == 0) ? cls5 : 3 - cls5;
+            if (wave < 4) for (int tk = blockIdx.x; tk < 256; tk += G) {
+                if (mask5 & 2) sample_gemm_task<1>((const bf16*)(ws + WS_MIX) + (size_t)MP * 1024, (const bf16*)(ws + WS_WOUT), 1024, tk & 63, 64 * (tk >> 6) + 16 * wave, lane, SEpiOut{P.x_s, (bf16*)(ws + WS_H1B)});
+                if (mask5 & 1) sample_gemm_task<1>((const bf16*)(ws + WS_PB) + (size_t)MP * 256, (const bf16*)(ws + WS_WPLE), 256, tk & 63, 64 * (tk >> 6) + 16 * wave, lane, SEpiE{(bf16*)(ws + WS_E), (float*)(ws + WS_SSQ)}); }
+                __syncthreads();
+            }
+        }
     }
     SEAM(5);
     if (IN(6)) { PHASE_IDS;
```

Measured after the change: 1.582 ms. 4.3% less time.
